# Kernel tuning notes

Hardware: AMD Instinct MI355X
Metric: run time of the kernel (lower is better)

## Reference

```python
"""Hybrid causal decoder trunk: DEPTH post-norm (DeepNorm) layers that interleave four token mixers.

Layer i uses mixer (i mod 4): 0 stick-breaking attention, 1 MoBA block-sparse attention,
2 sliding-window grouped-query attention with per-head sinks, 3 dilated sliding-window attention
(three dilation head groups combined by their softmax denominators).
Every mixer branch is gated Mamba-block style: its input projection also emits a gate z of the
branch width and the layer computes y = W_out(mixer(x) * silu(z)); then x <- LayerNorm(alpha*x + y).
Input x: (BATCH, SEQ, D_MODEL) float32. Output: (BATCH, SEQ, D_MODEL).
"""
import jax
import jax.numpy as jnp
from jax import lax
import numpy as np

D_MODEL = 1024
BATCH = 4
SEQ = 8192
DEPTH = 4

HEAD_DIM = 64
N_HEADS = D_MODEL // HEAD_DIM
D_INNER = N_HEADS * HEAD_DIM
N_MIXERS = 4
ROPE_THETA = 500000.0
ROT_DIM = HEAD_DIM // 4
Q_BLOCK = 128
LN_EPS = 1e-5
DN_ALPHA = (2.0 * DEPTH) ** 0.25
DN_BETA = (8.0 * DEPTH) ** -0.25
MOBA_BLOCK = 256
MOBA_TOPK = 3
MOBA_Q_CHUNK = 16
SWA_WINDOW = 128
SWA_KV_HEADS = 4
DILATED_GROUPS = ((128, 1), (512, 4), (2048, 16))

SB_IN = 4 * D_INNER
MOBA_IN = 4 * D_INNER
SWA_IN = 2 * D_INNER + 2 * SWA_KV_HEADS * HEAD_DIM
DIL_IN = (3 * len(DILATED_GROUPS) + 1) * D_INNER


def layer_norm(x, g, b):
    xf = x.astype(jnp.float32)
    mu = jnp.mean(xf, axis=-1, keepdims=True)
    var = jnp.mean(jnp.square(xf - mu), axis=-1, keepdims=True)
    return ((xf - mu) * lax.rsqrt(var + LN_EPS) * g + b).astype(x.dtype)


def split_cols(p, sizes):
    idx = [int(c) for c in np.cumsum(sizes)[:-1]]
    return jnp.split(p, idx, axis=-1)


def rope_tables(seq_len):
    pos = jnp.arange(seq_len, dtype=jnp.float32)
    inv = ROPE_THETA ** (-jnp.arange(0, ROT_DIM, 2, dtype=jnp.float32) / ROT_DIM)
    ang = pos[:, None] * inv[None, :]
    return jnp.cos(ang)[:, None, :], jnp.sin(ang)[:, None, :]


def partial_rope(x, cos, sin):
    half = ROT_DIM // 2
    x1 = x[..., :half].astype(jnp.float32)
    x2 = x[..., half:ROT_DIM].astype(jnp.float32)
    r1 = (x1 * cos - x2 * sin).astype(x.dtype)
    r2 = (x2 * cos + x1 * sin).astype(x.dtype)
    return jnp.concatenate([r1, r2, x[..., ROT_DIM:]], axis=-1)


def stick_breaking_attn(q, k, v):
    B, S, H, Dh = q.shape
    nb = S // Q_BLOCK
    scale = Dh ** -0.5
    qb = q.reshape(B, nb, Q_BLOCK, H, Dh).transpose(1, 0, 3, 2, 4)
    kt = k.transpose(0, 2, 1, 3)
    vt = v.transpose(0, 2, 1, 3)
    kpos = jnp.arange(S)

    def one_block(args):
        qi, bi = args
        tpos = bi * Q_BLOCK + jnp.arange(Q_BLOCK)
        before = kpos[None, :] < tpos[:, None]
        z = jnp.einsum('bhqd,bhsd->bhqs', qi, kt).astype(jnp.float32) * scale
        log_1m = jnp.where(before, jax.nn.log_sigmoid(-z), 0.0)
        between = lax.cumsum(log_1m, axis=3, reverse=True) - log_1m
        log_a = jnp.where(before, jax.nn.log_sigmoid(z) + between, -jnp.inf)
        return jnp.einsum('bhqs,bhsd->bhqd', jnp.exp(log_a).astype(vt.dtype), vt)

    out = lax.map(one_block, (qb, jnp.arange(nb)))
    return out.transpose(1, 0, 3, 2, 4).reshape(B, S, H, Dh)


def moba_attn(q, k, v):
    B, S, H, Dh = q.shape
    scale = Dh ** -0.5
    nkb = -(-S // MOBA_BLOCK)
    pad = nkb * MOBA_BLOCK - S
    qt = q.transpose(0, 2, 1, 3)
    kp = jnp.pad(k.transpose(0, 2, 1, 3), ((0, 0), (0, 0), (0, pad), (0, 0)))
    vp = jnp.pad(v.transpose(0, 2, 1, 3), ((0, 0), (0, 0), (0, pad), (0, 0)))
    kblk = kp.reshape(B, H, nkb, MOBA_BLOCK, Dh)
    vblk = vp.reshape(B, H, nkb, MOBA_BLOCK, Dh)
    k_mean = jnp.mean(kblk.astype(jnp.float32), axis=3)
    gate = jnp.einsum('bhsd,bhnd->bhsn', qt.astype(jnp.float32), k_mean)
    q_blk = jnp.arange(S) // MOBA_BLOCK
    fully_past = jnp.arange(nkb)[None, :] < q_blk[:, None]
    gate = jnp.where(fully_past, gate, -jnp.inf)
    topk = min(MOBA_TOPK, nkb)
    _, sel = lax.top_k(gate, topk)
    sel_ok = sel < q_blk[:, None]

    C = MOBA_Q_CHUNK
    nc = S // C
    n_sel = topk * MOBA_BLOCK
    q_c = qt.reshape(B, H, nc, C, Dh).transpose(2, 0, 1, 3, 4)
    sel_c = sel.reshape(B, H, nc, C, topk).transpose(2, 0, 1, 3, 4)
    ok_c = sel_ok.reshape(B, H, nc, C, topk).transpose(2, 0, 1, 3, 4)
    b_idx = jnp.arange(B)[:, None, None, None]
    h_idx = jnp.arange(H)[None, :, None, None]

    def one_chunk(args):
        qc, selc, okc, ci = args
        t = ci * C + jnp.arange(C)
        k_sel = kblk[b_idx, h_idx, selc]
        v_sel = vblk[b_idx, h_idx, selc]
        own = (ci * C) // MOBA_BLOCK * MOBA_BLOCK
        k_own = lax.dynamic_slice_in_dim(kp, own, MOBA_BLOCK, axis=2)
        v_own = lax.dynamic_slice_in_dim(vp, own, MOBA_BLOCK, axis=2)
        s_sel = jnp.einsum('bhqd,bhqnkd->bhqnk', qc, k_sel).astype(jnp.float32) * scale
        s_sel = jnp.where(okc[..., None], s_sel, -jnp.inf).reshape(B, H, C, n_sel)
        s_own = jnp.einsum('bhqd,bhkd->bhqk', qc, k_own).astype(jnp.float32) * scale
        s_own = jnp.where((own + jnp.arange(MOBA_BLOCK))[None, :] <= t[:, None], s_own, -jnp.inf)
        p = jax.nn.softmax(jnp.concatenate([s_sel, s_own], axis=-1), axis=-1).astype(v.dtype)
        o = jnp.einsum('bhqnk,bhqnkd->bhqd', p[..., :n_sel].reshape(B, H, C, topk, MOBA_BLOCK), v_sel)
        return o + jnp.einsum('bhqk,bhkd->bhqd', p[..., n_sel:], v_own)

    out = lax.map(one_chunk, (q_c, sel_c, ok_c, jnp.arange(nc)))
    return out.transpose(1, 0, 3, 2, 4).reshape(B, S, H, Dh)


def banded_attn(q, k, v, max_back, sink_logits=None):
    N, L, H, Dh = q.shape
    G = k.shape[2]
    R = H // G
    scale = Dh ** -0.5
    nb = -(-L // Q_BLOCK)
    Lp = nb * Q_BLOCK
    n_prev = -(-max_back // Q_BLOCK)
    span = (n_prev + 1) * Q_BLOCK
    qb = jnp.pad(q, ((0, 0), (0, Lp - L), (0, 0), (0, 0))).reshape(N, nb, Q_BLOCK, G, R, Dh)
    kv_pad = ((0, 0), (n_prev * Q_BLOCK, Lp - L), (0, 0), (0, 0))
    kp = jnp.pad(k, kv_pad)
    vp = jnp.pad(v, kv_pad)

    def band(t):
        return jnp.concatenate(
            [t[:, j * Q_BLOCK:j * Q_BLOCK + Lp].reshape(N, nb, Q_BLOCK, G, Dh) for j in range(n_prev + 1)],
            axis=2)

    kb = band(kp)
    vb = band(vp)
    s = jnp.einsum('nbqgrd,nbkgd->nbgrqk', qb, kb).astype(jnp.float32) * scale
    rel = jnp.arange(span) - n_prev * Q_BLOCK
    dist = jnp.arange(Q_BLOCK)[:, None] - rel[None, :]
    key_pos = (jnp.arange(nb) * Q_BLOCK)[:, None] + rel[None, :]
    valid = ((dist >= 0) & (dist <= max_back))[None] & (key_pos >= 0)[:, None, :]
    s = jnp.where(valid[None, :, None, None], s, -jnp.inf)
    m = jnp.max(s, axis=-1, keepdims=True)
    if sink_logits is not None:
        sink = sink_logits.astype(jnp.float32).reshape(1, 1, G, R, 1, 1)
        m = jnp.maximum(m, sink)
    e = jnp.exp(s - m)
    den = jnp.sum(e, axis=-1, keepdims=True)
    if sink_logits is not None:
        den = den + jnp.exp(sink - m)
    o = jnp.einsum('nbgrqk,nbkgd->nbqgrd', (e / den).astype(v.dtype), vb)
    lse = (m + jnp.log(den))[..., 0]
    o = o.reshape(N, Lp, H, Dh)[:, :L]
    lse = lse.transpose(0, 1, 4, 2, 3).reshape(N, Lp, H)[:, :L]
    return o, lse


def dilated_attn(q, k, v, window, dilation):
    B, S, H, Dh = q.shape
    L = S // dilation

    def to_streams(t):
        return t.reshape(B, L, dilation, H, Dh).transpose(0, 2, 1, 3, 4).reshape(B * dilation, L, H, Dh)

    o, lse = banded_attn(to_streams(q), to_streams(k), to_streams(v), window // dilation)
    o = o.reshape(B, dilation, L, H, Dh).transpose(0, 2, 1, 3, 4).reshape(B, S, H, Dh)
    lse = lse.reshape(B, dilation, L, H).transpose(0, 2, 1, 3).reshape(B, S, H)
    return o, lse


def stick_breaking_branch(h, w_in):
    B, S, _ = h.shape
    q, k, v, z = split_cols(h @ w_in, (D_INNER, D_INNER, D_INNER, D_INNER))
    shp = (B, S, N_HEADS, HEAD_DIM)
    y = stick_breaking_attn(q.reshape(shp), k.reshape(shp), v.reshape(shp))
    return y.reshape(B, S, D_INNER), z


def moba_branch(h, w_in, cos, sin):
    B, S, _ = h.shape
    q, k, v, z = split_cols(h @ w_in, (D_INNER, D_INNER, D_INNER, D_INNER))
    shp = (B, S, N_HEADS, HEAD_DIM)
    q = partial_rope(q.reshape(shp), cos, sin)
    k = partial_rope(k.reshape(shp), cos, sin)
    y = moba_attn(q, k, v.reshape(shp))
    return y.reshape(B, S, D_INNER), z


def swa_branch(h, w_in, sinks, cos, sin):
    B, S, _ = h.shape
    kvw = SWA_KV_HEADS * HEAD_DIM
    q, k, v, z = split_cols(h @ w_in, (D_INNER, kvw, kvw, D_INNER))
    q = partial_rope(q.reshape(B, S, N_HEADS, HEAD_DIM), cos, sin)
    k = partial_rope(k.reshape(B, S, SWA_KV_HEADS, HEAD_DIM), cos, sin)
    v = v.reshape(B, S, SWA_KV_HEADS, HEAD_DIM)
    y, _ = banded_attn(q, k, v, SWA_WINDOW - 1, sinks)
    return y.reshape(B, S, D_INNER), z


def dilated_branch(h, w_in, cos, sin):
    B, S, _ = h.shape
    n_g = len(DILATED_GROUPS)
    parts = split_cols(h @ w_in, (D_INNER,) * (3 * n_g + 1))
    z = parts[-1]
    shp = (B, S, N_HEADS, HEAD_DIM)
    outs = []
    lses = []
    for g, (window, dil) in enumerate(DILATED_GROUPS):
        q = partial_rope(parts[3 * g].reshape(shp), cos, sin)
        k = partial_rope(parts[3 * g + 1].reshape(shp), cos, sin)
        v = parts[3 * g + 2].reshape(shp)
        o, lse = dilated_attn(q, k, v, window, dil)
        outs.append(o)
        lses.append(lse)
    wts = jax.nn.softmax(jnp.stack(lses), axis=0)
    o_all = jnp.stack(outs)
    y = jnp.einsum('gbsh,gbshd->bshd', wts.astype(o_all.dtype), o_all)
    return y.reshape(B, S, D_INNER), z


def setup_inputs(seed: int = 0) -> dict:
    key = jax.random.key(seed)
    ks = jax.random.split(key, 20)

    def w(k, fan_in, fan_out, scale=1.0):
        return jax.random.normal(k, (fan_in, fan_out), jnp.float32) * (scale * fan_in ** -0.5)

    def gain(k):
        return 1.0 + 0.02 * jax.random.normal(k, (D_MODEL,), jnp.float32)

    def bias(k):
        return 0.02 * jax.random.normal(k, (D_MODEL,), jnp.float32)

    return {
        'x': jax.random.normal(ks[0], (BATCH, SEQ, D_MODEL), jnp.float32),
        'sb_w_in': w(ks[1], D_MODEL, SB_IN),
        'sb_w_out': w(ks[2], D_INNER, D_MODEL, DN_BETA),
        'ln0_g': gain(ks[3]),
        'ln0_b': bias(ks[4]),
        'moba_w_in': w(ks[5], D_MODEL, MOBA_IN),
        'moba_w_out': w(ks[6], D_INNER, D_MODEL, DN_BETA),
        'ln1_g': gain(ks[7]),
        'ln1_b': bias(ks[8]),
        'swa_w_in': w(ks[9], D_MODEL, SWA_IN),
        'swa_sinks': 0.5 * jax.random.normal(ks[10], (N_HEADS,), jnp.float32),
        'swa_w_out': w(ks[11], D_INNER, D_MODEL, DN_BETA),
        'ln2_g': gain(ks[12]),
        'ln2_b': bias(ks[13]),
        'dil_w_in': w(ks[14], D_MODEL, DIL_IN),
        'dil_w_out': w(ks[15], D_INNER, D_MODEL, DN_BETA),
        'ln3_g': gain(ks[16]),
        'ln3_b': bias(ks[17]),
    }


def reference(x, sb_w_in, sb_w_out, ln0_g, ln0_b, moba_w_in, moba_w_out, ln1_g, ln1_b,
              swa_w_in, swa_sinks, swa_w_out, ln2_g, ln2_b, dil_w_in, dil_w_out, ln3_g, ln3_b):
    S = x.shape[1]
    cos, sin = rope_tables(S)
    mixers = (
        lambda h: stick_breaking_branch(h, sb_w_in),
        lambda h: moba_branch(h, moba_w_in, cos, sin),
        lambda h: swa_branch(h, swa_w_in, swa_sinks, cos, sin),
        lambda h: dilated_branch(h, dil_w_in, cos, sin),
    )
    w_outs = (sb_w_out, moba_w_out, swa_w_out, dil_w_out)
    ln_gs = (ln0_g, ln1_g, ln2_g, ln3_g)
    ln_bs = (ln0_b, ln1_b, ln2_b, ln3_b)
    for i in range(DEPTH):
        m = i % N_MIXERS
        y, z = mixers[m](x)
        out = (y * jax.nn.silu(z)) @ w_outs[m]
        x = layer_norm(DN_ALPHA * x + out, ln_gs[m], ln_bs[m])
    return x
```

## Files before the change

### kernel.hip

```cpp
#include <hip/hip_runtime.h>
#include <hip/hip_cooperative_groups.h>
#include <cstdio>
#include <cstdint>
#include <cmath>
namespace cg = cooperative_groups;
namespace pg8 {
#define PG8_LAS __attribute__((address_space(3)))
typedef unsigned short bf16_t;
typedef short bf16x8 __attribute__((ext_vector_type(8)));
typedef float f32x4 __attribute__((ext_vector_type(4)));
typedef unsigned u32x4 __attribute__((ext_vector_type(4)));
typedef unsigned u32x2 __attribute__((ext_vector_type(2)));
constexpr int BM = 256, BK = 64, HALF = 128, HTB = HALF * BK * 2  , STAGE_BYTES = 8 * HTB, NXCD = 8, WGM = 8;

__host__ __device__ __forceinline__ int lds_byte(int r, int c) { const int st = (r >> 4) * 2 + (c >> 5), rr = r & 15, cc = c & 31, ob = rr * 64 + cc * 2; return st * 1024 + (ob ^ (((ob >> 9) & 1) << 5)); }
__host__ __device__ __forceinline__ void stage_rc(int b, int& R, int& C) { const int st = b / 1024, sb = b % 1024, swz = sb ^ (((sb >> 9) & 1) << 5); R = (st >> 1) * 16 + swz / 64; C = (st & 1) * 32 + (swz % 64) / 2; }
__host__ __device__ __forceinline__ int perm32(int rho) { const int n = rho >> 4, i = rho & 15; return 8 * (i >> 2) + 4 * n + (i & 3); }

struct Unit { int pm, pn; };
struct Gemm { const bf16_t* A; const bf16_t* Bt; int M, N, K; };

struct StaticOrder {
    int nM, nN, nwg, G, c;
    __host__ __device__ void init(int M, int N, int G_, int c_) { nM = M / BM; nN = N / BM; nwg = nM * nN; G = G_; c = c_; }
    __host__ __device__ bool next(int i, Unit& u) const {
        const long L = (long)i * G + c; if (L >= nwg) return false;
        int wgid = (int)L; { const int q = nwg / NXCD, r = nwg % NXCD, xcd = wgid % NXCD, off = wgid / NXCD; wgid = (xcd < r ? xcd * (q + 1) : r * (q + 1) + (xcd - r) * q) + off; }
        const int nig = WGM * nN, gid = wgid / nig, fm = gid * WGM, gsz = (nM - fm) < WGM ? (nM - fm) : WGM;
        u.pm = fm + ((wgid % nig) % gsz); u.pn = (wgid % nig) / gsz; return true;
    }
    __device__ __forceinline__ void a_ready(const Unit&) const {}
    __device__ __forceinline__ void done(const Unit&) const {}
};

__device__ __forceinline__ unsigned cvt_pk_bf16(float lo, float hi) { unsigned r; asm volatile("v_cvt_pk_bf16_f32 %0, %1, %2" : "=v"(r) : "v"(lo), "v"(hi)); return r; }
struct EpiIn {
    static constexpr bool PERM = true, AFTER_DRAIN = false;
    bf16_t* O; int ldc; int layer; const float* rope;
    const float* stats; const float* cs; const float* cb; int row_off;
    __device__ __forceinline__ void operator()(const f32x4 (&acc)[2][2][4][2], const Unit& u, int wr, int wc, int fr, int fq) const {
        const int colt = u.pn * BM;
        int kind;
        if (layer == 0) { const int part = colt >> 10; kind = part == 0 ? 3 : (part == 3 ? 4 : 0); }
        else if (layer == 1) { const int part = colt >> 10; kind = part == 0 ? 2 : (part == 1 ? 1 : (part == 3 ? 4 : 0)); }
        else if (layer == 2) { kind = colt < 1024 ? 2 : (colt == 1024 ? 1 : (colt == 1280 ? 0 : 4)); }
        else { const int part = colt >> 10; const int t3 = part % 3; kind = part == 9 ? 4 : (t3 == 0 ? 2 : (t3 == 1 ? 1 : 0)); }
        const bool rope_on = (kind == 1 || kind == 2) && ((wc & 1) == 0);
        const float sc = (kind == 2 || kind == 3) ? 0.125f : 1.0f;
        const int row0 = u.pm * BM + wr * 64 + fr, col0 = colt + wc * 32 + 8 * fq;
        const bool fold = stats != nullptr;
#pragma unroll
        for (int bj = 0; bj < 2; ++bj) {
            f32x4 cs0 = {0.f, 0.f, 0.f, 0.f}, cs1 = cs0, cb0 = cs0, cb1 = cs0;
            if (fold) { const float* cp = cs + col0 + bj * HALF; const float* bp = cb + col0 + bj * HALF; cs0 = *(const f32x4*)cp; cs1 = *(const f32x4*)(cp + 4); cb0 = *(const f32x4*)bp; cb1 = *(const f32x4*)(bp + 4); }
#pragma unroll
            for (int ai = 0; ai < 2; ++ai)
#pragma unroll
                for (int m = 0; m < 4; ++m) {
                    const int row = row0 + ai * HALF + m * 16;
                    f32x4 v0 = acc[ai][bj][m][0], v1 = acc[ai][bj][m][1];
                    if (fold) { const float s1 = stats[2 * (size_t)(row + row_off)], s2 = stats[2 * (size_t)(row + row_off) + 1]; const float mu = s1 * (1.f / 1024.f), var = s2 * (1.f / 1024.f) - mu * mu;
                        const float rstd = 1.f / sqrtf(var + 1e-5f); v0 = (v0 - cs0 * mu) * rstd + cb0; v1 = (v1 - cs1 * mu) * rstd + cb1; }
                    if (rope_on) {
                        const float* rp = rope + (size_t)(row & 8191) * 16; f32x4 c0 = *(const f32x4*)rp, c1 = *(const f32x4*)(rp + 4), s0 = *(const f32x4*)(rp + 8), s1 = *(const f32x4*)(rp + 12);
                        if (fq == 0) { s0 = -s0; s1 = -s1; } if (fq >= 2) { c0 = (f32x4){1.f, 1.f, 1.f, 1.f}; c1 = c0; s0 = (f32x4){0.f, 0.f, 0.f, 0.f}; s1 = s0; }
                        f32x4 o0, o1;
#pragma unroll
                        for (int e = 0; e < 4; ++e) { o0[e] = __shfl_xor(v0[e], 16); o1[e] = __shfl_xor(v1[e], 16); }
                        v0 = v0 * c0 + o0 * s0; v1 = v1 * c1 + o1 * s1;
                    }
                    v0 = v0 * sc; v1 = v1 * sc;
                    if (kind == 4) {
#pragma unroll
                        for (int e = 0; e < 4; ++e) { v0[e] = v0[e] * __builtin_amdgcn_rcpf(1.f + __builtin_amdgcn_exp2f(-1.4426950408889634f * v0[e])); v1[e] = v1[e] * __builtin_amdgcn_rcpf(1.f + __builtin_amdgcn_exp2f(-1.4426950408889634f * v1[e])); }
                    }
                    u32x4 w; w.x = cvt_pk_bf16(v0[0], v0[1]); w.y = cvt_pk_bf16(v0[2], v0[3]); w.z = cvt_pk_bf16(v1[0], v1[1]); w.w = cvt_pk_bf16(v1[2], v1[3]);
                    *(u32x4*)(O + (size_t)row * ldc + col0 + bj * HALF) = w;
                }
        }
    }
};
struct EpiOut {
    static constexpr bool PERM = false, AFTER_DRAIN = false;
    const float* X; float* T; float alpha; const float* st_prev; const float* gp; const float* bp; float* st_out; bf16_t* XNo;
    __device__ __forceinline__ void operator()(const f32x4 (&acc)[2][2][4][2], const Unit& u, int wr, int wc, int fr, int fq) const {
        const int row0 = u.pm * BM + wr * 64 + fr, col0 = u.pn * BM + wc * 32 + 4 * fq;
        const bool prev = st_prev != nullptr;
        f32x4 gv[2][2], bv[2][2];
#pragma unroll
        for (int bj = 0; bj < 2; ++bj)
#pragma unroll
            for (int n = 0; n < 2; ++n) { if (prev) { gv[bj][n] = *(const f32x4*)(gp + col0 + bj * HALF + 16 * n); bv[bj][n] = *(const f32x4*)(bp + col0 + bj * HALF + 16 * n); } else { gv[bj][n] = (f32x4){1.f, 1.f, 1.f, 1.f}; bv[bj][n] = (f32x4){0.f, 0.f, 0.f, 0.f}; } }
#pragma unroll
        for (int ai = 0; ai < 2; ++ai)
#pragma unroll
            for (int m = 0; m < 4; ++m) {
                const int row = row0 + ai * HALF + m * 16; const size_t ro = (size_t)row * 1024 + col0;
                float mu = 0.f, rstd = 1.f;
                if (prev) { const float s1 = st_prev[2 * (size_t)row], s2 = st_prev[2 * (size_t)row + 1]; mu = s1 * (1.f / 1024.f); rstd = 1.f / sqrtf(s2 * (1.f / 1024.f) - mu * mu + 1e-5f); }
                float a1 = 0.f, a2 = 0.f;
#pragma unroll
                for (int bj = 0; bj < 2; ++bj)
#pragma unroll
                    for (int n = 0; n < 2; ++n) { const size_t o = ro + bj * HALF + 16 * n; f32x4 x = *(const f32x4*)(X + o);
                        if (prev) x = (x - mu) * rstd * gv[bj][n] + bv[bj][n];
                        const f32x4 t = x * alpha + acc[ai][bj][m][n]; *(f32x4*)(T + o) = t;
                        if (st_out) { a1 += (t[0] + t[1]) + (t[2] + t[3]); a2 += (t[0] * t[0] + t[1] * t[1]) + (t[2] * t[2] + t[3] * t[3]);
                            u32x2 w; w.x = cvt_pk_bf16(t[0], t[1]); w.y = cvt_pk_bf16(t[2], t[3]); *(u32x2*)(XNo + o) = w; } }
                if (st_out) { a1 += __shfl_xor(a1, 16); a1 += __shfl_xor(a1, 32); a2 += __shfl_xor(a2, 16); a2 += __shfl_xor(a2, 32);
                    if (fq == 0) { __hip_atomic_fetch_add(st_out + 2 * (size_t)row, a1, __ATOMIC_RELAXED, __HIP_MEMORY_SCOPE_AGENT); __hip_atomic_fetch_add(st_out + 2 * (size_t)row + 1, a2, __ATOMIC_RELAXED, __HIP_MEMORY_SCOPE_AGENT); } }
            }
    }
};
template <class Epi, class Sched, bool ALIGN_EPI = false, bool SP2 = false>
__device__ __forceinline__ void gemm_phase(PG8_LAS unsigned char* lds, const Gemm g, const Sched& S, const Epi& E) {
    int tid_ = threadIdx.x; asm volatile("" : "+v"(tid_));
    const int tid = tid_, wid = __builtin_amdgcn_readfirstlane(tid >> 6), lane = tid & 63, wr = wid >> 2, wc = wid & 3, fr = lane & 15, fq = lane >> 4;
    const int K = g.K, nt = K / BK;
    unsigned voffA[2], voffB[2];
#pragma unroll
    for (int i = 0; i < 2; ++i) { int R, C; stage_rc(tid * 16 + i * 8192, R, C); const int Rb = Epi::PERM ? ((R & ~31) + perm32(R & 31)) : R;
        voffA[i] = (unsigned)(R * K + C) * 2u; voffB[i] = (unsigned)(Rb * K + C) * 2u; }
    const size_t kstep = (size_t)(BK * 2);
    const size_t hstep = (size_t)HALF * K * 2;
    const size_t tstep = 2 * hstep;
    const unsigned ldsw = (unsigned)wid * 1024u;
    const int aoff = lds_byte(wr * 64 + fr, fq * 8), boff = lds_byte(wc * 32 + fr, fq * 8);
#define PG8_SA(b, h) (((b) * 2 + (h)) * HTB)
#define PG8_SB(b, h) ((4 + (b) * 2 + (h)) * HTB)
#define PG8_STAGE(bufoff, gbase, voff) do { _Pragma("unroll") for (int _i = 0; _i < 2; ++_i) \
        __builtin_amdgcn_global_load_lds((const unsigned*)((const char*)(gbase) + (voff)[_i]), (PG8_LAS unsigned*)(lds + (bufoff) + ldsw + _i * 8192), 16, 0, 0); } while (0)
#define PG8_LDA(dst, b, h) do { _Pragma("unroll") for (int m = 0; m < 4; ++m) _Pragma("unroll") for (int k = 0; k < 2; ++k) dst[m][k] = *(const PG8_LAS bf16x8*)(lds + PG8_SA(b, h) + aoff + m * 2048 + k * 1024); } while (0)
#define PG8_LDB(dst, b, h) do { _Pragma("unroll") for (int n = 0; n < 2; ++n) _Pragma("unroll") for (int k = 0; k < 2; ++k) dst[n][k] = *(const PG8_LAS bf16x8*)(lds + PG8_SB(b, h) + boff + n * 2048 + k * 1024); } while (0)
#define PG8_MMA(ai, bj, At, Bt) do { __builtin_amdgcn_s_setprio(1); _Pragma("unroll") for (int m = 0; m < 4; ++m) _Pragma("unroll") for (int n = 0; n < 2; ++n) _Pragma("unroll") for (int k = 0; k < 2; ++k) \
        acc[ai][bj][m][n] = __builtin_amdgcn_mfma_f32_16x16x32_bf16(Bt[n][k], At[m][k], acc[ai][bj][m][n], 0, 0, 0); __builtin_amdgcn_s_setprio(0); } while (0)
#define PG8_WAIT_V(n) asm volatile("s_waitcnt vmcnt(" #n ")" ::: "memory")
#define PG8_WAIT_L(n) asm volatile("s_waitcnt lgkmcnt(" #n ")" ::: "memory")
#define PG8_BAR __builtin_amdgcn_s_barrier()
#define PG8_SCHED __builtin_amdgcn_sched_barrier(0)
    Unit cur, nxt; int ui = 0;
    if (!S.next(0, cur)) return;
    f32x4 acc[2][2][4][2];
#pragma unroll
    for (int a = 0; a < 2; ++a)
#pragma unroll
        for (int b = 0; b < 2; ++b)
#pragma unroll
            for (int m = 0; m < 4; ++m)
#pragma unroll
                for (int n = 0; n < 2; ++n) acc[a][b][m][n] = (f32x4){0.f, 0.f, 0.f, 0.f};
    bf16x8 At[4][2], B0[2][2], B1[2][2];
    const char* cA = (const char*)g.A + (size_t)cur.pm * tstep; const char* cB = (const char*)g.Bt + (size_t)cur.pn * tstep;
    S.a_ready(cur);
    if constexpr (SP2) {
        PG8_STAGE(PG8_SB(0, 0), cB, voffB); PG8_STAGE(PG8_SB(0, 1), cB + hstep, voffB); PG8_STAGE(PG8_SA(0, 0), cA, voffA); PG8_STAGE(PG8_SA(0, 1), cA + hstep, voffA);
        if (wr == 1) PG8_BAR;
        PG8_WAIT_V(2); PG8_BAR;
        PG8_STAGE(PG8_SB(1, 0), cB + kstep, voffB); PG8_STAGE(PG8_SA(1, 0), cA + kstep, voffA); PG8_STAGE(PG8_SB(1, 1), cB + hstep + kstep, voffB);
        PG8_WAIT_V(6); PG8_BAR;
    } else {
        PG8_STAGE(PG8_SB(0, 0), cB, voffB); PG8_STAGE(PG8_SA(0, 0), cA, voffA); PG8_STAGE(PG8_SB(0, 1), cB + hstep, voffB); PG8_STAGE(PG8_SA(0, 1), cA + hstep, voffA);
        if (wr == 1) PG8_BAR;
        PG8_WAIT_V(4); PG8_BAR;
        PG8_STAGE(PG8_SB(1, 0), cB + kstep, voffB); PG8_STAGE(PG8_SA(1, 0), cA + kstep, voffA); PG8_STAGE(PG8_SB(1, 1), cB + hstep + kstep, voffB);
        PG8_WAIT_V(6); PG8_BAR;
    }
    for (;;) {
        const bool has_next = S.next(ui + 1, nxt);
        const char* nA = has_next ? (const char*)g.A + (size_t)nxt.pm * tstep : cA; const char* nB = has_next ? (const char*)g.Bt + (size_t)nxt.pn * tstep : cB;
        for (int t = 0; t < nt; t += 2) {
            const bool last = (t == nt - 2);
            const char* a1 = cA + (size_t)(t + 1) * kstep;
            const char* a2 = last ? nA : cA + (size_t)(t + 2) * kstep; const char* b2 = last ? nB : cB + (size_t)(t + 2) * kstep;
            const char* a3 = a2 + kstep; const char* b3 = b2 + kstep;
            if (last && has_next) S.a_ready(nxt);
            if constexpr (SP2) {
            PG8_LDB(B0, 0, 0); PG8_LDB(B1, 0, 1); PG8_SCHED; PG8_LDA(At, 0, 0); PG8_STAGE(PG8_SA(1, 1), a1 + hstep, voffA);
            PG8_WAIT_V(8); PG8_WAIT_L(0); PG8_BAR; PG8_MMA(0, 0, At, B0); PG8_MMA(0, 1, At, B1); PG8_BAR; PG8_SCHED;
            PG8_LDA(At, 0, 1); PG8_STAGE(PG8_SB(0, 0), b2, voffB); PG8_STAGE(PG8_SB(0, 1), b2 + hstep, voffB); PG8_STAGE(PG8_SA(0, 0), a2, voffA);
            PG8_WAIT_V(8); PG8_WAIT_L(0); PG8_BAR; PG8_MMA(1, 0, At, B0); PG8_MMA(1, 1, At, B1); PG8_BAR; PG8_SCHED;
            PG8_LDB(B0, 1, 0); PG8_LDB(B1, 1, 1); PG8_SCHED; PG8_LDA(At, 1, 0); PG8_STAGE(PG8_SA(0, 1), a2 + hstep, voffA);
            PG8_WAIT_V(8); PG8_WAIT_L(0); PG8_BAR; PG8_MMA(0, 0, At, B0); PG8_MMA(0, 1, At, B1); PG8_BAR; PG8_SCHED;
            PG8_LDA(At, 1, 1); PG8_STAGE(PG8_SB(1, 0), b3, voffB); PG8_STAGE(PG8_SB(1, 1), b3 + hstep, voffB); PG8_STAGE(PG8_SA(1, 0), a3, voffA);
            PG8_WAIT_V(8); PG8_WAIT_L(0); PG8_BAR; PG8_MMA(1, 0, At, B0); PG8_MMA(1, 1, At, B1); PG8_BAR; PG8_SCHED;
            } else {
            PG8_LDB(B0, 0, 0); PG8_SCHED; PG8_LDA(At, 0, 0); PG8_STAGE(PG8_SA(1, 1), a1 + hstep, voffA);
            PG8_WAIT_L(8); PG8_BAR; PG8_WAIT_L(0); PG8_MMA(0, 0, At, B0); PG8_BAR; PG8_SCHED;
            PG8_LDB(B1, 0, 1); PG8_STAGE(PG8_SB(0, 0), b2, voffB);
            PG8_BAR; PG8_WAIT_L(0); PG8_MMA(0, 1, At, B1); PG8_BAR;
            PG8_LDA(At, 0, 1); PG8_STAGE(PG8_SA(0, 0), a2, voffA);
            PG8_BAR; PG8_WAIT_L(0); PG8_MMA(1, 0, At, B0); PG8_BAR; PG8_SCHED;
            PG8_STAGE(PG8_SB(0, 1), b2 + hstep, voffB);
            PG8_WAIT_V(6); PG8_BAR; PG8_MMA(1, 1, At, B1); PG8_BAR;
            PG8_LDB(B0, 1, 0); PG8_SCHED; PG8_LDA(At, 1, 0); PG8_STAGE(PG8_SA(0, 1), a2 + hstep, voffA);
            PG8_WAIT_L(8); PG8_BAR; PG8_WAIT_L(0); PG8_MMA(0, 0, At, B0); PG8_BAR; PG8_SCHED;
            PG8_LDB(B1, 1, 1); PG8_STAGE(PG8_SB(1, 0), b3, voffB);
            PG8_BAR; PG8_WAIT_L(0); PG8_MMA(0, 1, At, B1); PG8_BAR;
            PG8_LDA(At, 1, 1); PG8_STAGE(PG8_SA(1, 0), a3, voffA);
            PG8_BAR; PG8_WAIT_L(0); PG8_MMA(1, 0, At, B0); PG8_BAR; PG8_SCHED;
            PG8_STAGE(PG8_SB(1, 1), b3 + hstep, voffB);
            PG8_WAIT_V(6); PG8_BAR; PG8_MMA(1, 1, At, B1); PG8_BAR;
            }
        }
        if constexpr (ALIGN_EPI) { if (wr == 0) PG8_BAR; }
        if constexpr (!Epi::AFTER_DRAIN) { E(acc, cur, wr, wc, fr, fq); S.done(cur); }
        if (!has_next) break;
#pragma unroll
        for (int a = 0; a < 2; ++a)
#pragma unroll
            for (int b = 0; b < 2; ++b)
#pragma unroll
                for (int m = 0; m < 4; ++m)
#pragma unroll
                    for (int n = 0; n < 2; ++n) acc[a][b][m][n] = (f32x4){0.f, 0.f, 0.f, 0.f};
        cur = nxt; cA = nA; cB = nB; ++ui;
        if constexpr (ALIGN_EPI) { if (wr == 1) PG8_BAR; }
    }
    PG8_WAIT_V(0);
    if constexpr (!ALIGN_EPI) { if (wr == 0) PG8_BAR; }
    PG8_BAR;
    if constexpr (Epi::AFTER_DRAIN) { E.fused(acc, cur, wr, wc, fr, fq, lds, wid, lane); S.done(cur); }
#undef PG8_SA
#undef PG8_SB
#undef PG8_STAGE
#undef PG8_LDA
#undef PG8_LDB
#undef PG8_MMA
#undef PG8_WAIT_V
#undef PG8_WAIT_L
#undef PG8_BAR
#undef PG8_SCHED
}
}
#define LAS __attribute__((address_space(3)))
typedef unsigned short bf16_t;
typedef short bf16x8 __attribute__((ext_vector_type(8)));
typedef short s16x4 __attribute__((ext_vector_type(4)));
typedef float f32x4 __attribute__((ext_vector_type(4)));
typedef unsigned u32x4 __attribute__((ext_vector_type(4)));
typedef unsigned u32x2 __attribute__((ext_vector_type(2)));

constexpr int SEQ = 8192, NBATCH = 4, MTOK = NBATCH * SEQ, DM = 1024, NWAVES = 8;
constexpr float LOG2E = 1.4426950408889634f, LN2F = 0.6931471805599453f, LN_EPS = 1e-5f, DN_ALPHA = 1.681792830507429f;
constexpr size_t MiB = 1u << 20;
constexpr size_t WS_ROPE = 0, WS_KMH = 512 * 1024, WS_KML = 768 * 1024, WS_LSE = 1 * MiB;
constexpr size_t WS_WIN0 = 10 * MiB, WS_WIN1 = 18 * MiB, WS_WIN2 = 26 * MiB, WS_WIN3 = 31 * MiB, WS_WOUT = 51 * MiB;
constexpr size_t WS_XN = 59 * MiB, WS_YG = 123 * MiB, WS_QKV = 187 * MiB, WS_END = 507 * MiB;
constexpr int LDS_BYTES = 147456, RING_BYTES = 131072, MISC_OFF = RING_BYTES + 320;
constexpr size_t WS_BAR = 9 * MiB, BAR_BYTES = 1 * MiB, WS_STATS = WS_BAR + 16 * 1024, WS_CS = WS_BAR + 784 * 1024, WS_CB = WS_CS + 120 * 1024;
constexpr int CSLD = 10240;

__device__ __forceinline__ unsigned f2bf(float f) { unsigned u = __builtin_bit_cast(unsigned, f); return (u + 0x7fffu + ((u >> 16) & 1u)) >> 16; }
__device__ __forceinline__ unsigned pk2(float lo, float hi) { return pg8::cvt_pk_bf16(lo, hi); }
__device__ __forceinline__ float bf2f(unsigned short b) { return __builtin_bit_cast(float, (unsigned)b << 16); }
__device__ __forceinline__ float bflo(unsigned w) { return __builtin_bit_cast(float, w << 16); }
__device__ __forceinline__ float bfhi(unsigned w) { return __builtin_bit_cast(float, w & 0xffff0000u); }
__device__ __forceinline__ float wave_sum(float v) {
#pragma unroll
    for (int o = 1; o < 64; o <<= 1) v += __shfl_xor(v, o);
    return v;
}
__device__ __forceinline__ float fexp2(float x) { return __builtin_amdgcn_exp2f(x); }
__device__ __forceinline__ float flog2(float x) { return __builtin_amdgcn_logf(x); }

template <bool FOLD>
__device__ __forceinline__ void transpose_item(const float* W, int K, int N, bf16_t* WT, LAS float* scr, int item, int lane, const float* gp, const float* bp, float* cs, float* cb) {
    const int nblk = N / 32, kb = item / nblk, nb = item % nblk, k0 = 64 * kb, n0 = 32 * nb;
    float wv[32];
#pragma unroll
    for (int i = 0; i < 32; ++i) wv[i] = W[(size_t)(k0 + 2 * i + (lane >> 5)) * N + n0 + (lane & 31)];
    if (FOLD) { float cbp = 0.f;
#pragma unroll
        for (int i = 0; i < 32; ++i) { const int k = k0 + 2 * i + (lane >> 5); cbp += bp[k] * wv[i]; wv[i] *= gp[k]; }
        cbp += __shfl_xor(cbp, 32);
        if (lane < 32) __hip_atomic_fetch_add(cb + n0 + lane, cbp, __ATOMIC_RELAXED, __HIP_MEMORY_SCOPE_AGENT); }
#pragma unroll
    for (int i = 0; i < 32; ++i) scr[(2 * i + (lane >> 5)) * 33 + (lane & 31)] = wv[i];
    asm volatile("s_waitcnt lgkmcnt(0)" ::: "memory");
    const int c = lane & 7;
#pragma unroll
    for (int j = 0; j < 4; ++j) { const int n = (lane >> 3) + 8 * j; const LAS float* s = scr + (8 * c) * 33 + n;
        u32x4 o; o.x = pk2(s[0 * 33], s[1 * 33]); o.y = pk2(s[2 * 33], s[3 * 33]); o.z = pk2(s[4 * 33], s[5 * 33]); o.w = pk2(s[6 * 33], s[7 * 33]);
        *(u32x4*)(WT + (size_t)(n0 + n) * K + k0 + 8 * c) = o;
        if (FOLD) { float a = (bflo(o.x) + bfhi(o.x)) + (bflo(o.y) + bfhi(o.y)) + (bflo(o.z) + bfhi(o.z)) + (bflo(o.w) + bfhi(o.w));
            a += __shfl_xor(a, 1); a += __shfl_xor(a, 2); a += __shfl_xor(a, 4);
            if (c == 0) __hip_atomic_fetch_add(cs + n0 + n, a, __ATOMIC_RELAXED, __HIP_MEMORY_SCOPE_AGENT); } }
    asm volatile("s_waitcnt lgkmcnt(0)" ::: "memory");
}

constexpr int NQ = 2, QW = 16 * NQ, VROW = 144;
#define MFMA16(a, b, c) __builtin_amdgcn_mfma_f32_16x16x32_bf16((a), (b), (c), 0, 0, 0)
__device__ __forceinline__ bf16x8 ldg8(const bf16_t* p) { return *(const bf16x8*)p; }
__device__ __forceinline__ s16x4 vtr(const LAS char* p) { return __builtin_bit_cast(s16x4, __builtin_amdgcn_ds_read_tr16_b64_v4i16((LAS s16x4*)p)); }

__device__ __forceinline__ void load_kfrag(bf16x8 (&kf)[2][2], const bf16_t* Kh, int ld, int tok0, int tok1, int g) {
    const bf16_t* p0 = Kh + (size_t)tok0 * ld + 8 * g; const bf16_t* p1 = Kh + (size_t)tok1 * ld + 8 * g;
    kf[0][0] = ldg8(p0); kf[0][1] = ldg8(p0 + 32); kf[1][0] = ldg8(p1); kf[1][1] = ldg8(p1 + 32);
}
__device__ __forceinline__ void load_vraw(u32x4 (&vr)[4], const bf16_t* Vh, int ld, const int (&vtok)[4], int lane) {
#pragma unroll
    for (int i = 0; i < 4; ++i) vr[i] = *(const u32x4*)(Vh + (size_t)vtok[i] * ld + 8 * (lane & 7));
}
__device__ __forceinline__ void stage_v(LAS char* vst, const u32x4 (&vr)[4], int lane) {
    asm volatile("" ::: "memory");
#pragma unroll
    for (int i = 0; i < 4; ++i) *(LAS u32x4*)(vst + ((lane >> 3) + 8 * i) * VROW + (lane & 7) * 16) = vr[i];
    asm volatile("" ::: "memory");
}
__device__ __forceinline__ void read_vfrag(bf16x8 (&vf)[4], const LAS char* vst, int lane) {
    const int g = lane >> 4, i16 = lane & 15, q = i16 >> 2, p = i16 & 3;
    const LAS char* base = vst + (4 * g + q) * VROW + 8 * p;
#pragma unroll
    for (int dt = 0; dt < 4; ++dt) { const s16x4 lo = vtr(base + 32 * dt), hi = vtr(base + 16 * VROW + 32 * dt);
        vf[dt] = (bf16x8){lo[0], lo[1], lo[2], lo[3], hi[0], hi[1], hi[2], hi[3]}; }
    asm volatile("" ::: "memory");
}
__device__ __forceinline__ void qk_tiles(f32x4& s0, f32x4& s1, const bf16x8 (&kf)[2][2], const bf16x8 (&qf)[2]) {
    const f32x4 z = {0.f, 0.f, 0.f, 0.f};
    s0 = MFMA16(kf[0][0], qf[0], z); s0 = MFMA16(kf[0][1], qf[1], s0);
    s1 = MFMA16(kf[1][0], qf[0], z); s1 = MFMA16(kf[1][1], qf[1], s1);
}
__device__ __forceinline__ bf16x8 pack_p(const f32x4& p0, const f32x4& p1) {
    u32x4 w; w.x = pk2(p0[0], p0[1]); w.y = pk2(p0[2], p0[3]); w.z = pk2(p1[0], p1[1]); w.w = pk2(p1[2], p1[3]);
    return __builtin_bit_cast(bf16x8, w);
}
__device__ __forceinline__ void softmax_pv(f32x4 s0, f32x4 s1, float& m, float& l, f32x4 (&o)[4], const bf16x8 (&vf)[4]) {
    float mx = fmaxf(fmaxf(fmaxf(s0[0], s0[1]), fmaxf(s0[2], s0[3])), fmaxf(fmaxf(s1[0], s1[1]), fmaxf(s1[2], s1[3])));
    mx = fmaxf(mx, __shfl_xor(mx, 16)); mx = fmaxf(mx, __shfl_xor(mx, 32));
    const float mn = fmaxf(m, mx), al = fexp2(m - mn); m = mn;
    f32x4 p0, p1;
#pragma unroll
    for (int e = 0; e < 4; ++e) { p0[e] = fexp2(s0[e] - mn); p1[e] = fexp2(s1[e] - mn); }
    l = l * al + ((p0[0] + p0[1]) + (p0[2] + p0[3])) + ((p1[0] + p1[1]) + (p1[2] + p1[3]));
    const bf16x8 pf = pack_p(p0, p1);
#pragma unroll
    for (int dt = 0; dt < 4; ++dt) { o[dt] = o[dt] * al; o[dt] = MFMA16(vf[dt], pf, o[dt]); }
}
__device__ __forceinline__ void store_gated(const f32x4 (&o)[4], float inv, const bf16_t* zrow, bf16_t* yrow, int g) {
#pragma unroll
    for (int dt = 0; dt < 4; ++dt) { const u32x2 zz = *(const u32x2*)(zrow + 16 * dt + 4 * g);
        u32x2 w; w.x = pk2(o[dt][0] * inv * bflo(zz.x), o[dt][1] * inv * bfhi(zz.x)); w.y = pk2(o[dt][2] * inv * bflo(zz.y), o[dt][3] * inv * bfhi(zz.y));
        *(u32x2*)(yrow + 16 * dt + 4 * g) = w; }
}

__device__ __forceinline__ void sb_unit(const bf16_t* QKV, bf16_t* YG, int b, int h, int t0, LAS char* vst, int lane) {
    constexpr int ld = 4096;
    const int g = lane >> 4, ql = lane & 15;
    const bf16_t* Qh = QKV + h * 64; const bf16_t* Kh = QKV + 1024 + h * 64; const bf16_t* Vh = QKV + 2048 + h * 64; const bf16_t* Zh = QKV + 3072 + h * 64;
    const int rb = b * SEQ;
    bf16x8 qf[NQ][2]; f32x4 o[NQ][4]; float carry[NQ];
#pragma unroll
    for (int nq = 0; nq < NQ; ++nq) { const bf16_t* qp = Qh + (size_t)(rb + t0 + 16 * nq + ql) * ld + 8 * g; qf[nq][0] = ldg8(qp); qf[nq][1] = ldg8(qp + 32); carry[nq] = 0.f;
#pragma unroll
        for (int dt = 0; dt < 4; ++dt) o[nq][dt] = (f32x4){0.f, 0.f, 0.f, 0.f}; }
    bf16x8 kfn[2][2]; u32x4 vrn[4];
    { const int kb = t0 + QW - 32; int vt[4];
#pragma unroll
      for (int i = 0; i < 4; ++i) vt[i] = rb + kb + (lane >> 3) + 8 * i;
      load_kfrag(kfn, Kh, ld, rb + kb + ql, rb + kb + 16 + ql, g); load_vraw(vrn, Vh, ld, vt, lane); }
    for (int kb = t0 + QW - 32; kb >= 0; kb -= 32) {
        bf16x8 kf[2][2]; bf16x8 vf[4];
#pragma unroll
        for (int a = 0; a < 2; ++a)
#pragma unroll
            for (int c = 0; c < 2; ++c) kf[a][c] = kfn[a][c];
        stage_v(vst, vrn, lane);
        if (kb >= 32) { const int kn = kb - 32; int vt[4];
#pragma unroll
            for (int i = 0; i < 4; ++i) vt[i] = rb + kn + (lane >> 3) + 8 * i;
            load_kfrag(kfn, Kh, ld, rb + kn + ql, rb + kn + 16 + ql, g); load_vraw(vrn, Vh, ld, vt, lane); }
        read_vfrag(vf, vst, lane);
        bool alldone = true;
#pragma unroll
        for (int nq = 0; nq < NQ; ++nq) {
            const int t = t0 + 16 * nq + ql;
            if (kb >= t0 + 16 * nq + 16) continue;
            f32x4 z[2]; qk_tiles(z[0], z[1], kf, qf[nq]);
            f32x4 L[2], lb[2]; bool valid[2][4];
#pragma unroll
            for (int T = 0; T < 2; ++T)
#pragma unroll
                for (int e = 0; e < 4; ++e) { const float zz = z[T][e]; const int key = kb + 16 * T + 4 * g + e; valid[T][e] = key < t;
                    const float sp = fmaxf(zz, 0.f) + LN2F * flog2(1.f + fexp2(-LOG2E * fabsf(zz)));
                    L[T][e] = valid[T][e] ? -sp : 0.f; lb[T][e] = zz - sp; }
            float ex[2][4], G[2], TT[2];
#pragma unroll
            for (int T = 0; T < 2; ++T) { ex[T][3] = 0.f; ex[T][2] = L[T][3]; ex[T][1] = L[T][3] + L[T][2]; ex[T][0] = ex[T][1] + L[T][1]; const float tot = ex[T][0] + L[T][0];
                const float a1 = __shfl_down(tot, 16), a2 = __shfl_down(tot, 32), a3 = __shfl_down(tot, 48);
                G[T] = (g < 3 ? a1 : 0.f) + (g < 2 ? a2 : 0.f) + (g < 1 ? a3 : 0.f);
                TT[T] = __shfl(G[T] + tot, ql); }
            f32x4 p[2];
#pragma unroll
            for (int e = 0; e < 4; ++e) { const float b1 = carry[nq] + G[1] + ex[1][e], b0 = carry[nq] + TT[1] + G[0] + ex[0][e];
                p[1][e] = valid[1][e] ? fexp2(LOG2E * (lb[1][e] + b1)) : 0.f; p[0][e] = valid[0][e] ? fexp2(LOG2E * (lb[0][e] + b0)) : 0.f; }
            carry[nq] += TT[1] + TT[0];
            const bf16x8 pf = pack_p(p[0], p[1]);
#pragma unroll
            for (int dt = 0; dt < 4; ++dt) o[nq][dt] = MFMA16(vf[dt], pf, o[nq][dt]);
        }
#pragma unroll
        for (int nq = 0; nq < NQ; ++nq) alldone = alldone && (carry[nq] < -110.f);
        if (__all(alldone)) break;
    }
#pragma unroll
    for (int nq = 0; nq < NQ; ++nq) { const size_t row = (size_t)(rb + t0 + 16 * nq + ql); store_gated(o[nq], 1.f, Zh + row * ld, YG + row * DM + h * 64, g); }
}

template <int MODE>
__device__ __forceinline__ void band_unit(const bf16_t* Qh, const bf16_t* Kh, const bf16_t* Vh, int ld, int rowbase, int dil, int L, int i0, int max_back, float sink2, bool has_sink,
                                          const bf16_t* Zh, bf16_t* Yh, int yld, size_t yrow_off, float* lse, int h, LAS char* vst, int lane) {
    const int g = lane >> 4, ql = lane & 15;
    bf16x8 qf[NQ][2]; f32x4 o[NQ][4]; float m[NQ], l[NQ];
#pragma unroll
    for (int nq = 0; nq < NQ; ++nq) { const bf16_t* qp = Qh + (size_t)(rowbase + (i0 + 16 * nq + ql) * dil) * ld + 8 * g; qf[nq][0] = ldg8(qp); qf[nq][1] = ldg8(qp + 32);
        m[nq] = has_sink ? sink2 : -1e30f; l[nq] = (has_sink && g == 0) ? 1.f : 0.f;
#pragma unroll
        for (int dt = 0; dt < 4; ++dt) o[nq][dt] = (f32x4){0.f, 0.f, 0.f, 0.f}; }
    int kstart = i0 - 128; if (kstart < 0) kstart = 0;
    bf16x8 kfn[2][2]; u32x4 vrn[4];
#define BAND_PREFETCH(kb_) do { const int kb__ = (kb_); int vt[4]; \
        _Pragma("unroll") for (int i = 0; i < 4; ++i) { int kk = kb__ + (lane >> 3) + 8 * i; kk = kk > L - 1 ? L - 1 : kk; vt[i] = rowbase + kk * dil; } \
        int k0 = kb__ + ql, k1 = kb__ + 16 + ql; k0 = k0 > L - 1 ? L - 1 : k0; k1 = k1 > L - 1 ? L - 1 : k1; \
        load_kfrag(kfn, Kh, ld, rowbase + k0 * dil, rowbase + k1 * dil, g); load_vraw(vrn, Vh, ld, vt, lane); } while (0)
    BAND_PREFETCH(kstart);
    for (int kb = kstart; kb < i0 + QW; kb += 32) {
        bf16x8 kf[2][2]; bf16x8 vf[4];
#pragma unroll
        for (int a = 0; a < 2; ++a)
#pragma unroll
            for (int c = 0; c < 2; ++c) kf[a][c] = kfn[a][c];
        stage_v(vst, vrn, lane);
        if (kb + 32 < i0 + QW) BAND_PREFETCH(kb + 32);
        read_vfrag(vf, vst, lane);
#pragma unroll
        for (int nq = 0; nq < NQ; ++nq) {
            const int qlo = i0 + 16 * nq;
            if (kb > qlo + 15 || kb + 31 < qlo - max_back) continue;
            const int qi = qlo + ql;
            f32x4 s[2]; qk_tiles(s[0], s[1], kf, qf[nq]);
#pragma unroll
            for (int T = 0; T < 2; ++T)
#pragma unroll
                for (int e = 0; e < 4; ++e) { const int dist = qi - (kb + 16 * T + 4 * g + e); s[T][e] = (dist >= 0 && dist <= max_back) ? s[T][e] * LOG2E : -__builtin_inff(); }
            softmax_pv(s[0], s[1], m[nq], l[nq], o[nq], vf);
        }
    }
#undef BAND_PREFETCH
#pragma unroll
    for (int nq = 0; nq < NQ; ++nq) {
        float lt = l[nq]; lt += __shfl_xor(lt, 16); lt += __shfl_xor(lt, 32);
        const float inv = 1.f / lt; const int tok = rowbase + (i0 + 16 * nq + ql) * dil;
        if (MODE == 0) store_gated(o[nq], inv, Zh + (size_t)tok * ld, Yh + ((size_t)tok + yrow_off) * yld, g);
        else {
            bf16_t* op = Yh + (size_t)tok * yld;
#pragma unroll
            for (int dt = 0; dt < 4; ++dt) { u32x2 w; w.x = pk2(o[nq][dt][0] * inv, o[nq][dt][1] * inv); w.y = pk2(o[nq][dt][2] * inv, o[nq][dt][3] * inv); *(u32x2*)(op + 16 * dt + 4 * g) = w; }
            if (g == 0) lse[(size_t)tok * 16 + h] = (m[nq] + flog2(lt)) * LN2F;
        }
    }
}

constexpr int BL_KIMG = 0, BL_VIMG = 384 * VROW;
template <int MODE>
__device__ __forceinline__ void band_lds_phase(bf16_t* QKV, bf16_t* YG, float* LSE, const float* sinks, LAS unsigned char* lds, int G, int tid) {
    const int lane = tid & 63, wave = __builtin_amdgcn_readfirstlane(tid >> 6), g = lane >> 4, ql = lane & 15;
    LAS char* Kimg = (LAS char*)lds + BL_KIMG; LAS char* Vimg = (LAS char*)lds + BL_VIMG;
    constexpr int NUNITS = MODE == 0 ? NBATCH * 4 * (SEQ / 64) : 3 * 1024;
    constexpr int ld = MODE == 0 ? 2560 : 10240, QSPAN = MODE == 0 ? 64 : 256, max_back = MODE == 0 ? 127 : 128;
    u32x4 pre[12]; bf16x8 qn[2][2];
#define BL_DECODE(U_) \
    int d_dil, d_i0, d_rowbase, d_h0; const bf16_t* d_K; \
    if (MODE == 0) { const int chunk = (U_) & 127, bk = (U_) >> 7; d_dil = 1; d_i0 = chunk * 64; d_rowbase = (bk >> 2) * SEQ; d_h0 = (bk & 3) * 4; d_K = QKV + 1024 + (bk & 3) * 64; } \
    else { const int grp = (U_) >> 10, v = (U_) & 1023; d_dil = grp == 0 ? 1 : (grp == 1 ? 4 : 16); const int nch = (SEQ / 256) / d_dil; const int chunk = v % nch, rest = v / nch; d_h0 = rest & 15; const int s = rest >> 4; \
        d_rowbase = (s / d_dil) * SEQ + (s % d_dil); d_i0 = chunk * 256; d_K = QKV + (size_t)(3 * grp + 1) * 1024 + d_h0 * 64; } \
    const int d_kw0 = d_i0 >= 128 ? d_i0 - 128 : 0, d_nrows = d_i0 + QSPAN - d_kw0; const bf16_t* d_V = d_K + (MODE == 0 ? 256 : 1024);
#define BL_LOAD(U_) do { BL_DECODE(U_) \
        const unsigned voff = (unsigned)(((tid >> 3) * d_dil * ld + 8 * (tid & 7)) * 2); const size_t cstride = (size_t)64 * d_dil * ld * 2; \
        const char* kbp = (const char*)(d_K + (size_t)(d_rowbase + d_kw0 * d_dil) * ld); const char* vbp = (const char*)(d_V + (size_t)(d_rowbase + d_kw0 * d_dil) * ld); \
        _Pragma("unroll") for (int c = 0; c < 6; ++c) { if (64 * c < d_nrows) { pre[c] = *(const u32x4*)(kbp + c * cstride + voff); pre[6 + c] = *(const u32x4*)(vbp + c * cstride + voff); } } \
        { const int h_ = MODE == 0 ? d_h0 + (wave & 3) : d_h0, q0_ = MODE == 0 ? d_i0 + 32 * (wave >> 2) : d_i0 + 32 * wave; const bf16_t* Qh_ = MODE == 0 ? QKV + h_ * 64 : d_K - 1024; \
          _Pragma("unroll") for (int nq = 0; nq < 2; ++nq) { const bf16_t* qp = Qh_ + (size_t)(d_rowbase + (q0_ + 16 * nq + ql) * d_dil) * ld + 8 * g; qn[nq][0] = ldg8(qp); qn[nq][1] = ldg8(qp + 32); } } } while (0)
    int U = (int)blockIdx.x;
    if (U < NUNITS) BL_LOAD(U);
    for (; U < NUNITS; U += G) {
        BL_DECODE(U)
        __syncthreads();
        { LAS char* kw = Kimg + (tid >> 3) * VROW + (tid & 7) * 16; LAS char* vw = Vimg + (tid >> 3) * VROW + (tid & 7) * 16;
#pragma unroll
          for (int c = 0; c < 6; ++c) { if (64 * c < d_nrows) { *(LAS u32x4*)(kw + c * 64 * VROW) = pre[c]; *(LAS u32x4*)(vw + c * 64 * VROW) = pre[6 + c]; } } }
        __syncthreads();
        bf16x8 qf[2][2];
#pragma unroll
        for (int nq = 0; nq < 2; ++nq) { qf[nq][0] = qn[nq][0]; qf[nq][1] = qn[nq][1]; }
        if (U + G < NUNITS) BL_LOAD(U + G);
        const int h = MODE == 0 ? d_h0 + (wave & 3) : d_h0, q0 = MODE == 0 ? d_i0 + 32 * (wave >> 2) : d_i0 + 32 * wave;
        const bf16_t* Qh = MODE == 0 ? QKV + h * 64 : d_K - 1024;
        f32x4 o[2][4]; float m[2], l[2];
        const float sink2 = MODE == 0 ? sinks[h] * LOG2E : 0.f;
#pragma unroll
        for (int nq = 0; nq < 2; ++nq) {
            m[nq] = MODE == 0 ? sink2 : -1e30f; l[nq] = (MODE == 0 && g == 0) ? 1.f : 0.f;
#pragma unroll
            for (int dt = 0; dt < 4; ++dt) o[nq][dt] = (f32x4){0.f, 0.f, 0.f, 0.f}; }
        const int kstart = q0 >= 128 ? q0 - 128 : 0;
        const int i16q = ql >> 2, i16p = ql & 3;
        for (int kb = kstart; kb < q0 + 32; kb += 32) {
            const int kr = kb - d_kw0;
            bf16x8 kf[2][2], vf[4];
#pragma unroll
            for (int T = 0; T < 2; ++T) { const LAS char* kp = Kimg + (kr + 16 * T + ql) * VROW + 16 * g; kf[T][0] = *(const LAS bf16x8*)kp; kf[T][1] = *(const LAS bf16x8*)(kp + 64); }
            { const LAS char* vb = Vimg + (kr + 4 * g + i16q) * VROW + 8 * i16p;
#pragma unroll
              for (int dt = 0; dt < 4; ++dt) { const s16x4 lo = vtr(vb + 32 * dt), hi = vtr(vb + 16 * VROW + 32 * dt); vf[dt] = (bf16x8){lo[0], lo[1], lo[2], lo[3], hi[0], hi[1], hi[2], hi[3]}; } }
#pragma unroll
            for (int nq = 0; nq < 2; ++nq) {
                const int qlo = q0 + 16 * nq;
                if (kb > qlo + 15 || kb + 31 < qlo - max_back) continue;
                const int qi = qlo + ql;
                f32x4 s[2]; qk_tiles(s[0], s[1], kf, qf[nq]);
#pragma unroll
                for (int T = 0; T < 2; ++T)
#pragma unroll
                    for (int e = 0; e < 4; ++e) { const int dist = qi - (kb + 16 * T + 4 * g + e); s[T][e] = (dist >= 0 && dist <= max_back) ? s[T][e] * LOG2E : -__builtin_inff(); }
                softmax_pv(s[0], s[1], m[nq], l[nq], o[nq], vf);
            }
        }
#pragma unroll
        for (int nq = 0; nq < 2; ++nq) {
            float lt = l[nq]; lt += __shfl_xor(lt, 16); lt += __shfl_xor(lt, 32);
            const float inv = 1.f / lt; const int tok = d_rowbase + (q0 + 16 * nq + ql) * d_dil;
            if (MODE == 0) store_gated(o[nq], inv, QKV + (size_t)tok * ld + 1536 + h * 64, YG + (size_t)tok * DM + h * 64, g);
            else {
                bf16_t* op = (bf16_t*)Qh + (size_t)tok * ld;
#pragma unroll
                for (int dt = 0; dt < 4; ++dt) { u32x2 w; w.x = pk2(o[nq][dt][0] * inv, o[nq][dt][1] * inv); w.y = pk2(o[nq][dt][2] * inv, o[nq][dt][3] * inv); *(u32x2*)(op + 16 * dt + 4 * g) = w; }
                if (g == 0) LSE[(size_t)((U >> 10) * 16384 + tok) * 16 + h] = (m[nq] + flog2(lt)) * LN2F;
            }
        }
    }
    __syncthreads();
#undef BL_DECODE
#undef BL_LOAD
}

__device__ __forceinline__ void moba_own_unit(const bf16_t* QKV, const bf16_t* KMH, const bf16_t* KML, bf16_t* YG, float* LSE0, unsigned* SEL, int b, int h, int t0, LAS char* vst, int lane) {
    constexpr int ld = 4096;
    const int g = lane >> 4, ql = lane & 15;
    const bf16_t* Qh = QKV + h * 64; const bf16_t* Kh = QKV + 1024 + h * 64; const bf16_t* Vh = QKV + 2048 + h * 64;
    const int rb = b * SEQ, QB = t0 >> 8;
    bf16x8 qf[NQ][2]; f32x4 o[NQ][4]; float m[NQ], l[NQ];
#pragma unroll
    for (int nq = 0; nq < NQ; ++nq) { const bf16_t* qp = Qh + (size_t)(rb + t0 + 16 * nq + ql) * ld + 8 * g; qf[nq][0] = ldg8(qp); qf[nq][1] = ldg8(qp + 32); m[nq] = -1e30f; l[nq] = 0.f;
#pragma unroll
        for (int dt = 0; dt < 4; ++dt) o[nq][dt] = (f32x4){0.f, 0.f, 0.f, 0.f}; }
    {
        const bf16_t* kmh = KMH + (size_t)((b * 16 + h) * 32) * 64; const bf16_t* kml = KML + (size_t)((b * 16 + h) * 32) * 64;
        bf16x8 ah[2][2], al[2][2];
#pragma unroll
        for (int T = 0; T < 2; ++T)
#pragma unroll
            for (int ks = 0; ks < 2; ++ks) { ah[T][ks] = ldg8(kmh + (16 * T + ql) * 64 + 32 * ks + 8 * g); al[T][ks] = ldg8(kml + (16 * T + ql) * 64 + 32 * ks + 8 * g); }
#pragma unroll
        for (int nq = 0; nq < NQ; ++nq) {
            f32x4 gt[2];
#pragma unroll
            for (int T = 0; T < 2; ++T) { f32x4 a = {0.f, 0.f, 0.f, 0.f}; a = MFMA16(al[T][0], qf[nq][0], a); a = MFMA16(al[T][1], qf[nq][1], a); a = MFMA16(ah[T][0], qf[nq][0], a); a = MFMA16(ah[T][1], qf[nq][1], a); gt[T] = a; }
            float gv[8];
#pragma unroll
            for (int T = 0; T < 2; ++T)
#pragma unroll
                for (int e = 0; e < 4; ++e) gv[4 * T + e] = (16 * T + 4 * g + e) < QB ? gt[T][e] : -__builtin_inff();
            unsigned s = 0u;
#pragma unroll
            for (int r = 0; r < 3; ++r) {
                float bv = -__builtin_inff(); int bi = 64;
#pragma unroll
                for (int c = 0; c < 8; ++c) { const int idx = 16 * (c >> 2) + 4 * g + (c & 3); if (gv[c] > bv) { bv = gv[c]; bi = idx; } }
#pragma unroll
                for (int off = 16; off < 64; off <<= 1) { const float ov = __shfl_xor(bv, off); const int oi = __shfl_xor(bi, off); if (ov > bv || (ov == bv && oi < bi)) { bv = ov; bi = oi; } }
                if (bi < 32) { s |= 1u << bi;
#pragma unroll
                    for (int c = 0; c < 8; ++c) { const int idx = 16 * (c >> 2) + 4 * g + (c & 3); if (idx == bi) gv[c] = -__builtin_inff(); } }
            }
            if (g == 0) SEL[(size_t)(b * 16 + h) * SEQ + t0 + 16 * nq + ql] = s;
        }
    }
    const int kend = t0 + QW;
    bf16x8 kfn[2][2]; u32x4 vrn[4];
#define MOBA_PREFETCH(kb_) do { const int kb__ = rb + (kb_); int vt[4]; \
        _Pragma("unroll") for (int i = 0; i < 4; ++i) vt[i] = kb__ + (lane >> 3) + 8 * i; \
        load_kfrag(kfn, Kh, ld, kb__ + ql, kb__ + 16 + ql, g); load_vraw(vrn, Vh, ld, vt, lane); } while (0)
    MOBA_PREFETCH(QB * 256);
    for (int kb = QB * 256; kb < kend; kb += 32) {
        bf16x8 kf[2][2]; bf16x8 vf[4];
#pragma unroll
        for (int a = 0; a < 2; ++a)
#pragma unroll
            for (int c = 0; c < 2; ++c) kf[a][c] = kfn[a][c];
        stage_v(vst, vrn, lane);
        if (kb + 32 < kend) MOBA_PREFETCH(kb + 32);
        read_vfrag(vf, vst, lane);
#pragma unroll
        for (int nq = 0; nq < NQ; ++nq) {
            if (kb > t0 + 16 * nq + 15) continue;
            const int t = t0 + 16 * nq + ql;
            f32x4 s[2]; qk_tiles(s[0], s[1], kf, qf[nq]);
#pragma unroll
            for (int T = 0; T < 2; ++T)
#pragma unroll
                for (int e = 0; e < 4; ++e) { const int key = kb + 16 * T + 4 * g + e; s[T][e] = (key <= t) ? s[T][e] * LOG2E : -__builtin_inff(); }
            softmax_pv(s[0], s[1], m[nq], l[nq], o[nq], vf);
        }
    }
#undef MOBA_PREFETCH
#pragma unroll
    for (int nq = 0; nq < NQ; ++nq) { float lt = l[nq]; lt += __shfl_xor(lt, 16); lt += __shfl_xor(lt, 32);
        const float inv = 1.f / lt; const size_t row = (size_t)(rb + t0 + 16 * nq + ql); bf16_t* op = YG + row * DM + h * 64;
#pragma unroll
        for (int dt = 0; dt < 4; ++dt) { u32x2 w; w.x = pk2(o[nq][dt][0] * inv, o[nq][dt][1] * inv); w.y = pk2(o[nq][dt][2] * inv, o[nq][dt][3] * inv); *(u32x2*)(op + 16 * dt + 4 * g) = w; }
        if (g == 0) LSE0[row * 16 + h] = (m[nq] + flog2(lt)) * LN2F; }
}

constexpr int MR_KIMG = 0, MR_VIMG = 36864, MR_LIST = 73728, MR_CNT = 73728 + 32768;
__device__ __forceinline__ void moba_routed_unit(const bf16_t* QKV, const unsigned* SEL, bf16_t* YG, float* LSE0, bf16_t* PA, float* LSEA, bf16_t* PB, float* LSEB,
                                                 int b, int h, int j, LAS unsigned char* lds, int tid) {
    constexpr int ld = 4096;
    const int lane = tid & 63, wave = __builtin_amdgcn_readfirstlane(tid >> 6), g = lane >> 4, ql = lane & 15;
    LAS char* Kimg = (LAS char*)lds + MR_KIMG; LAS char* Vimg = (LAS char*)lds + MR_VIMG; LAS unsigned* list = (LAS unsigned*)(lds + MR_LIST); LAS unsigned* cnt = (LAS unsigned*)(lds + MR_CNT);
    __syncthreads();
    if (tid == 0) *cnt = 0u;
    const int rb = b * SEQ + j * 256;
#pragma unroll
    for (int i = 0; i < 4; ++i) { const int chunk = tid + 512 * i, row = chunk >> 3, c = chunk & 7; const bf16_t* src = QKV + (size_t)(rb + row) * ld + h * 64 + 8 * c;
        *(LAS u32x4*)(Kimg + row * VROW + c * 16) = *(const u32x4*)(src + 1024); *(LAS u32x4*)(Vimg + row * VROW + c * 16) = *(const u32x4*)(src + 2048); }
    __syncthreads();
    const unsigned* selp = SEL + (size_t)(b * 16 + h) * SEQ;
    {
        unsigned mks[16];
#pragma unroll
        for (int i = 0; i < 16; ++i) { const int tb = (j + 1) * 256 + wave * 64 + 512 * i; mks[i] = tb < SEQ ? selp[tb + lane] : 0u; }
#pragma unroll
        for (int i = 0; i < 16; ++i) { const int tb = (j + 1) * 256 + wave * 64 + 512 * i; if (tb >= SEQ) break;
            const unsigned mk = mks[i]; const bool hit = (mk >> j) & 1u;
            const unsigned long long bal = __ballot(hit); const unsigned nh = (unsigned)__popcll(bal);
            unsigned base = 0u; if (lane == 0 && nh) base = __hip_atomic_fetch_add(cnt, nh, __ATOMIC_RELAXED, __HIP_MEMORY_SCOPE_WORKGROUP);
            base = (unsigned)__builtin_amdgcn_readfirstlane((int)base);
            if (hit) { const unsigned rank = __builtin_popcount(mk & ((1u << j) - 1u)); const unsigned pos = base + (unsigned)__popcll(bal & ((1ull << lane) - 1ull)); list[pos] = (unsigned)(tb + lane) | (rank << 16); } }
    }
    __syncthreads();
    const int n = (int)*cnt, ntiles = (n + 15) >> 4;
    unsigned e_n = 0u; bool valid_n = false; bf16x8 q0n = {0, 0, 0, 0, 0, 0, 0, 0}, q1n = q0n; u32x2 ovn[4]; float oldn = 0.f;
#pragma unroll
    for (int dt = 0; dt < 4; ++dt) ovn[dt] = (u32x2){0u, 0u};
#define MR_FETCH(tile_) do { const int idx_ = 16 * (tile_) + ql; valid_n = idx_ < n; e_n = list[valid_n ? idx_ : n - 1]; const size_t row_ = (size_t)(b * SEQ + (int)(e_n & 0xffffu)); \
        const bf16_t* qp_ = QKV + row_ * ld + h * 64 + 8 * g; q0n = ldg8(qp_); q1n = ldg8(qp_ + 32); \
        if (valid_n && (e_n >> 16) == 0u) { oldn = LSE0[row_ * 16 + h]; const bf16_t* op_ = YG + row_ * DM + h * 64 + 4 * g; \
            _Pragma("unroll") for (int dt = 0; dt < 4; ++dt) ovn[dt] = *(const u32x2*)(op_ + 16 * dt); } } while (0)
    if (wave < ntiles) MR_FETCH(wave);
    for (int tile = wave; tile < ntiles; tile += NWAVES) {
        const bool valid = valid_n; const unsigned e = e_n; const int t = (int)(e & 0xffffu), rank = (int)(e >> 16);
        const size_t row = (size_t)(b * SEQ + t);
        const bf16x8 q0 = q0n, q1 = q1n; const float old = oldn; u32x2 ov[4];
#pragma unroll
        for (int dt = 0; dt < 4; ++dt) ov[dt] = ovn[dt];
        if (tile + NWAVES < ntiles) MR_FETCH(tile + NWAVES);
        f32x4 s[16]; float mx = -1e30f;
#pragma unroll
        for (int T = 0; T < 16; ++T) { const LAS char* kp = Kimg + (16 * T + ql) * VROW + 16 * g; const bf16x8 a0 = *(const LAS bf16x8*)kp, a1 = *(const LAS bf16x8*)(kp + 64);
            f32x4 a = {0.f, 0.f, 0.f, 0.f}; a = MFMA16(a0, q0, a); a = MFMA16(a1, q1, a); s[T] = a * LOG2E; mx = fmaxf(mx, fmaxf(fmaxf(s[T][0], s[T][1]), fmaxf(s[T][2], s[T][3]))); }
        mx = fmaxf(mx, __shfl_xor(mx, 16)); mx = fmaxf(mx, __shfl_xor(mx, 32));
        float l = 0.f; f32x4 o[4];
#pragma unroll
        for (int dt = 0; dt < 4; ++dt) o[dt] = (f32x4){0.f, 0.f, 0.f, 0.f};
        const int i16q = ql >> 2, i16p = ql & 3;
#pragma unroll
        for (int k8 = 0; k8 < 8; ++k8) { f32x4 p0, p1;
#pragma unroll
            for (int c = 0; c < 4; ++c) { p0[c] = fexp2(s[2 * k8][c] - mx); p1[c] = fexp2(s[2 * k8 + 1][c] - mx); }
            l += ((p0[0] + p0[1]) + (p0[2] + p0[3])) + ((p1[0] + p1[1]) + (p1[2] + p1[3]));
            const bf16x8 pf = pack_p(p0, p1);
            const LAS char* vb = Vimg + (32 * k8 + 4 * g + i16q) * VROW + 8 * i16p;
#pragma unroll
            for (int dt = 0; dt < 4; ++dt) { const s16x4 lo = vtr(vb + 32 * dt), hi = vtr(vb + 16 * VROW + 32 * dt);
                const bf16x8 vf = (bf16x8){lo[0], lo[1], lo[2], lo[3], hi[0], hi[1], hi[2], hi[3]}; o[dt] = MFMA16(vf, pf, o[dt]); } }
        l += __shfl_xor(l, 16); l += __shfl_xor(l, 32);
        const float inv = 1.f / l, lse = (mx + flog2(l)) * LN2F;
        if (valid) {
            if (rank == 0) {
                const float mm = fmaxf(old, lse); const float wo = fexp2((old - mm) * LOG2E), wn = fexp2((lse - mm) * LOG2E); const float i2 = 1.f / (wo + wn);
                const float co = wo * i2, cn = wn * i2 * inv; bf16_t* op = YG + row * DM + h * 64;
#pragma unroll
                for (int dt = 0; dt < 4; ++dt) {
                    u32x2 w; w.x = pk2(co * bflo(ov[dt].x) + cn * o[dt][0], co * bfhi(ov[dt].x) + cn * o[dt][1]); w.y = pk2(co * bflo(ov[dt].y) + cn * o[dt][2], co * bfhi(ov[dt].y) + cn * o[dt][3]); *(u32x2*)(op + 16 * dt + 4 * g) = w; }
                if (g == 0) LSE0[row * 16 + h] = mm + flog2(wo + wn) * LN2F;
            } else {
                bf16_t* op = (rank == 1 ? PA : PB) + row * DM + h * 64; float* lp = (rank == 1 ? LSEA : LSEB);
#pragma unroll
                for (int dt = 0; dt < 4; ++dt) { u32x2 w; w.x = pk2(o[dt][0] * inv, o[dt][1] * inv); w.y = pk2(o[dt][2] * inv, o[dt][3] * inv); *(u32x2*)(op + 16 * dt + 4 * g) = w; }
                if (g == 0) lp[row * 16 + h] = lse;
            }
        }
    }
#undef MR_FETCH
}

#define XB_TMO      128
#define XB_XCNT(j)  (256  + 64 * (j))
#define XB_XSUB(j)  (1280 + 64 * (j))
#define XB_XGEN(j)  (2304 + 64 * (j))
#define XB_TOP      3328
#define XB_TOPGEN   3392
#define XCD_BAR_WORDS 3456
#define XB_SPIN_CAP (1u << 18)

__device__ __forceinline__ unsigned xb_ld(unsigned* p)              { return __hip_atomic_load(p, __ATOMIC_RELAXED, __HIP_MEMORY_SCOPE_AGENT); }
__device__ __forceinline__ unsigned xb_add(unsigned* p, unsigned v) { return __hip_atomic_fetch_add(p, v, __ATOMIC_RELAXED, __HIP_MEMORY_SCOPE_AGENT); }
__device__ __forceinline__ unsigned xb_xcc_id() { return (unsigned)__builtin_amdgcn_s_getreg((3 << 11) | 20) & 0xFu; }
#define XB_SPIN(cond, bar) do { unsigned _sp = 0; while (cond) { __builtin_amdgcn_s_sleep(1); \
    if ((++_sp & 255u) == 0u) { if (xb_ld(&(bar)[XB_TMO])) break; if (_sp > XB_SPIN_CAP) { atomicAdd(&(bar)[XB_TMO], 1u); break; } } } } while (0)

struct XcdBarrier {
    unsigned* bar; unsigned x;
    volatile LAS unsigned* st;
};

__device__ __forceinline__ XcdBarrier xcd_barrier_post(unsigned* bar, volatile LAS unsigned* st) {
    XcdBarrier b; b.bar = bar; b.x = xb_xcc_id(); b.st = st;
    if (threadIdx.x == 0) (void)xb_add(&bar[XB_XCNT(b.x)], 1u);
    return b;
}
__device__ __forceinline__ void xcd_barrier_complete(unsigned* bar, unsigned x, unsigned& nloc, unsigned& nx) {
    const unsigned G = gridDim.x * gridDim.y * gridDim.z;
    unsigned sum, cnt, mine, sp = 0u;
    for (;;) {
        sum = 0u; cnt = 0u; mine = 0u;
#pragma unroll
        for (unsigned j = 0; j < 16; ++j) { const unsigned c = xb_ld(&bar[XB_XCNT(j)]); sum += c; cnt += (c > 0u) ? 1u : 0u; mine = (j == x) ? c : mine; }
        if (sum == G) break;
        __builtin_amdgcn_s_sleep(1);
        if ((++sp & 255u) == 0u) { if (xb_ld(&bar[XB_TMO])) break; if (sp > XB_SPIN_CAP) { atomicAdd(&bar[XB_TMO], 1u); break; } }
    }
    nloc = mine > 0u ? mine : 1u; nx = cnt > 0u ? cnt : 1u;
}

__device__ __forceinline__ void xcd_barrier(const XcdBarrier& b) {
    asm volatile("s_waitcnt vmcnt(0)" ::: "memory");
    __syncthreads();
    if (threadIdx.x == 0) {
        unsigned* bar = b.bar;
        __builtin_amdgcn_s_waitcnt(0);
        unsigned nloc = b.st[0], nx = b.st[1];
        if (nloc == 0u) { xcd_barrier_complete(bar, b.x, nloc, nx); b.st[0] = nloc; b.st[1] = nx; }
        const unsigned old = xb_add(&bar[XB_XSUB(b.x)], 1u);
        const unsigned gen = old / nloc;
        if (old + 1u == (gen + 1u) * nloc) {
            __builtin_amdgcn_fence(__ATOMIC_RELEASE, "agent");
            asm volatile("s_waitcnt vmcnt(0)" ::: "memory");
            const unsigned og = xb_add(&bar[XB_TOP], 1u);
            const unsigned tg = og / nx;
            if (og + 1u == (tg + 1u) * nx) xb_add(&bar[XB_TOPGEN], 1u);
            else XB_SPIN(xb_ld(&bar[XB_TOPGEN]) == tg, bar);
            __builtin_amdgcn_fence(__ATOMIC_ACQUIRE, "agent");
            xb_add(&bar[XB_XGEN(b.x)], 1u);
            asm volatile("s_waitcnt vmcnt(0)" ::: "memory");
        } else {
            XB_SPIN(xb_ld(&bar[XB_XGEN(b.x)]) == gen, bar);
            __builtin_amdgcn_fence(__ATOMIC_ACQUIRE, "agent");
            asm volatile("s_waitcnt vmcnt(0)" ::: "memory");
        }
    }
    __syncthreads();
}

struct Args { const float* in[18]; float* out; unsigned char* ws; int ph_lo, ph_hi; };
constexpr int N_PHASES = 24;

__global__ void __launch_bounds__(NWAVES * 64, 2) hybrid_fwd(Args args) {
    extern __shared__ __attribute__((aligned(16))) unsigned char lds[];
    cg::grid_group grid = cg::this_grid();
    LAS unsigned char* ldsl = (LAS unsigned char*)lds;
    const int tid = threadIdx.x, lane = tid & 63, wave = __builtin_amdgcn_readfirstlane(tid >> 6);
    const int G = gridDim.x, gw = blockIdx.x * NWAVES + wave, NGW = G * NWAVES;
    unsigned char* ws = args.ws;
    float* rope = (float*)(ws + WS_ROPE);
    bf16_t* KMH = (bf16_t*)(ws + WS_KMH); bf16_t* KML = (bf16_t*)(ws + WS_KML); float* LSE0 = (float*)(ws + WS_LSE); float* LSEA = (float*)(ws + WS_LSE + 2 * MiB); float* LSEB = (float*)(ws + WS_LSE + 4 * MiB); unsigned* SEL = (unsigned*)(ws + WS_LSE + 6 * MiB);
    bf16_t* WIN[4] = {(bf16_t*)(ws + WS_WIN0), (bf16_t*)(ws + WS_WIN1), (bf16_t*)(ws + WS_WIN2), (bf16_t*)(ws + WS_WIN3)};
    bf16_t* WOUT = (bf16_t*)(ws + WS_WOUT);
    bf16_t* XN = (bf16_t*)(ws + WS_XN); bf16_t* YG = (bf16_t*)(ws + WS_YG); bf16_t* QKV = (bf16_t*)(ws + WS_QKV); bf16_t* PA = (bf16_t*)(ws + WS_QKV + 256 * MiB); bf16_t* PB = XN;
    float* X = args.out;
    LAS char* vst = (LAS char*)(ldsl + wave * 16384);
    const int lo = args.ph_lo, hi = args.ph_hi;
#define IN(k) (lo <= (k) && (k) < hi)
    if (tid < 64) ((LAS unsigned*)(ldsl + MISC_OFF))[tid] = 0u;
    __syncthreads();
    (void)xcd_barrier_post((unsigned*)(ws + WS_BAR), (volatile LAS unsigned*)(ldsl + MISC_OFF) + 8);
    int ph = 0;
#define PH_IF if (IN(ph))
#define PH_END do { if (IN(ph) && IN(ph + 1)) { if (ph == 0) grid.sync(); else { XcdBarrier bar_; { unsigned* bp_ = (unsigned*)(args.ws + WS_BAR); asm volatile("" : "+s"(bp_)); bar_.bar = bp_; } bar_.x = xb_xcc_id(); bar_.st = (volatile LAS unsigned*)(ldsl + MISC_OFF) + 8; xcd_barrier(bar_); } } ++ph; } while (0)

    PH_IF {
        LAS float* scr = (LAS float*)(ldsl + wave * 16384);
        const int n_in[4] = {4096, 4096, 2560, 10240}; const int w_in_idx[4] = {1, 5, 9, 14}; const int w_out_idx[4] = {2, 6, 11, 15};
#pragma unroll
        for (int mi = 0; mi < 8; ++mi) {
            const int N = mi < 4 ? n_in[mi] : 1024; const int items = 16 * (N / 32);
            const float* W = mi < 4 ? args.in[w_in_idx[mi]] : args.in[w_out_idx[mi - 4]];
            bf16_t* WT = mi < 4 ? WIN[mi] : WOUT + (size_t)(mi - 4) * 1024 * 1024;
            if (mi >= 1 && mi <= 3) { const int gi[4] = {0, 3, 7, 12}; const float* gp = args.in[gi[mi]]; const float* bp = args.in[gi[mi] + 1];
                float* cs = (float*)(ws + WS_CS) + (mi - 1) * CSLD; float* cb = (float*)(ws + WS_CB) + (mi - 1) * CSLD;
                for (int it = gw; it < items; it += NGW) transpose_item<true>(W, 1024, N, WT, scr, it, lane, gp, bp, cs, cb); }
            else for (int it = gw; it < items; it += NGW) transpose_item<false>(W, 1024, N, WT, scr, it, lane, nullptr, nullptr, nullptr, nullptr);
        }
        const int gt = blockIdx.x * (NWAVES * 64) + tid, NGT = G * NWAVES * 64;
        for (int idx = gt; idx < SEQ * 8; idx += NGT) { const int pos = idx >> 3, i = idx & 7;
            const float inv = (float)pow(500000.0, -(double)i / 8.0); const float ang = (float)pos * inv;
            double sn, cs; sincos((double)ang, &sn, &cs); rope[pos * 16 + i] = (float)cs; rope[pos * 16 + 8 + i] = (float)sn; }
        const float* x = args.in[0];
        for (size_t idx = gt; idx < (size_t)MTOK * DM / 8; idx += (size_t)NGT * 4) {
            f32x4 a[4], c[4];
#pragma unroll
            for (int r = 0; r < 4; ++r) { if (idx + (size_t)r * NGT < (size_t)MTOK * DM / 8) { a[r] = *(const f32x4*)(x + (idx + (size_t)r * NGT) * 8); c[r] = *(const f32x4*)(x + (idx + (size_t)r * NGT) * 8 + 4); } }
#pragma unroll
            for (int r = 0; r < 4; ++r) if (idx + (size_t)r * NGT < (size_t)MTOK * DM / 8) { u32x4 w; w.x = pk2(a[r][0], a[r][1]); w.y = pk2(a[r][2], a[r][3]); w.z = pk2(c[r][0], c[r][1]); w.w = pk2(c[r][2], c[r][3]); *(u32x4*)(XN + (idx + (size_t)r * NGT) * 8) = w; } }
    }
    PH_END;

#define GEMM_IN(layer_, A_, Mrows_, N_, rowoff_) do { pg8::Gemm gg{(A_), WIN[layer_], (Mrows_), (N_), DM}; pg8::StaticOrder S; S.init((Mrows_), (N_), G, (int)blockIdx.x); \
        pg8::EpiIn E{QKV, (N_), (layer_), rope, (layer_) == 0 ? nullptr : (const float*)(ws + WS_STATS) + (size_t)((layer_) - 1) * MTOK * 2, (const float*)(ws + WS_CS) + ((layer_) - 1) * CSLD, (const float*)(ws + WS_CB) + ((layer_) - 1) * CSLD, (rowoff_)}; \
        pg8::gemm_phase<pg8::EpiIn, pg8::StaticOrder, true, true>(ldsl, gg, S, E); } while (0)
#define GEMM_OUT(layer_, Xsrc_, gidx_) do { pg8::Gemm gg{YG, WOUT + (size_t)(layer_) * 1024 * 1024, MTOK, DM, DM}; pg8::StaticOrder S; S.init(MTOK, DM, G, (int)blockIdx.x); \
        pg8::EpiOut E{(Xsrc_), X, DN_ALPHA, (layer_) == 0 ? nullptr : (const float*)(ws + WS_STATS) + (size_t)((layer_) - 1) * MTOK * 2, args.in[gidx_], args.in[(gidx_) + 1], \
                      (layer_) == 3 ? nullptr : (float*)(ws + WS_STATS) + (size_t)(layer_) * MTOK * 2, XN}; \
        pg8::gemm_phase<pg8::EpiOut, pg8::StaticOrder, true, true>(ldsl, gg, S, E); } while (0)
#define LN_PHASE(gidx_, bidx_, write_xn_) do { const float* gp = args.in[gidx_]; const float* bp = args.in[bidx_]; \
        f32x4 gv[4], bv[4]; _Pragma("unroll") for (int jj = 0; jj < 4; ++jj) { gv[jj] = *(const f32x4*)(gp + 4 * lane + 256 * jj); bv[jj] = *(const f32x4*)(bp + 4 * lane + 256 * jj); } \
        for (int r = gw; r < MTOK; r += NGW) { float* xr = X + (size_t)r * DM + 4 * lane; f32x4 v[4]; float s = 0.f; \
            _Pragma("unroll") for (int jj = 0; jj < 4; ++jj) { v[jj] = *(const f32x4*)(xr + 256 * jj); s += (v[jj][0] + v[jj][1]) + (v[jj][2] + v[jj][3]); } \
            const float mean = wave_sum(s) * (1.f / DM); float s2 = 0.f; \
            _Pragma("unroll") for (int jj = 0; jj < 4; ++jj) { v[jj] = v[jj] - mean; s2 += (v[jj][0] * v[jj][0] + v[jj][1] * v[jj][1]) + (v[jj][2] * v[jj][2] + v[jj][3] * v[jj][3]); } \
            const float rstd = 1.f / sqrtf(wave_sum(s2) * (1.f / DM) + LN_EPS); \
            _Pragma("unroll") for (int jj = 0; jj < 4; ++jj) { v[jj] = v[jj] * rstd * gv[jj] + bv[jj]; *(f32x4*)(xr + 256 * jj) = v[jj]; \
                if (write_xn_) { u32x2 w; w.x = pk2(v[jj][0], v[jj][1]); w.y = pk2(v[jj][2], v[jj][3]); *(u32x2*)(XN + (size_t)r * DM + 4 * lane + 256 * jj) = w; } } } } while (0)

    PH_IF GEMM_IN(0, XN, MTOK, 4096, 0);
    PH_END;
    PH_IF { for (int u = gw; u < NBATCH * 16 * (SEQ / QW); u += NGW) { const int bh = u & 63, q64 = u >> 6; sb_unit(QKV, YG, bh >> 4, bh & 15, q64 * QW, vst, lane); } }
    PH_END;
    PH_IF GEMM_OUT(0, args.in[0], 3);
    PH_END;
    PH_IF GEMM_IN(1, XN, MTOK, 4096, 0);
    PH_END;
    PH_IF {
        for (int u = gw; u < NBATCH * 16 * 32; u += NGW) { const int j = u & 31, bh = u >> 5, b = bh >> 4, h = bh & 15;
            const bf16_t* kp = QKV + (size_t)(b * SEQ + j * 256 + (lane >> 3)) * 4096 + 1024 + h * 64 + 8 * (lane & 7);
            float a[8] = {0.f, 0.f, 0.f, 0.f, 0.f, 0.f, 0.f, 0.f};
#pragma unroll 4
            for (int i = 0; i < 32; ++i) { const u32x4 w = *(const u32x4*)(kp + (size_t)(8 * i) * 4096);
                a[0] += bflo(w.x); a[1] += bfhi(w.x); a[2] += bflo(w.y); a[3] += bfhi(w.y); a[4] += bflo(w.z); a[5] += bfhi(w.z); a[6] += bflo(w.w); a[7] += bfhi(w.w); }
#pragma unroll
            for (int e = 0; e < 8; ++e) { a[e] += __shfl_xor(a[e], 8); a[e] += __shfl_xor(a[e], 16); a[e] += __shfl_xor(a[e], 32); a[e] *= (1.f / 256.f); }
            if (lane < 8) { unsigned hh[8], ll[8];
#pragma unroll
                for (int e = 0; e < 8; ++e) { hh[e] = f2bf(a[e]); ll[e] = f2bf(a[e] - __builtin_bit_cast(float, hh[e] << 16)); }
                u32x4 wh, wl; wh.x = hh[0] | (hh[1] << 16); wh.y = hh[2] | (hh[3] << 16); wh.z = hh[4] | (hh[5] << 16); wh.w = hh[6] | (hh[7] << 16);
                wl.x = ll[0] | (ll[1] << 16); wl.y = ll[2] | (ll[3] << 16); wl.z = ll[4] | (ll[5] << 16); wl.w = ll[6] | (ll[7] << 16);
                *(u32x4*)(KMH + (size_t)u * 64 + 8 * lane) = wh; *(u32x4*)(KML + (size_t)u * 64 + 8 * lane) = wl; }
        }
    }
    PH_END;
    PH_IF {
        for (int u = gw; u < NBATCH * 16 * (SEQ / QW); u += NGW) { const int bh = u & 63; int q64 = u >> 6; if ((q64 >> 5) & 1) q64 = (q64 & ~31) + 31 - (q64 & 31);
            moba_own_unit(QKV, KMH, KML, YG, LSE0, SEL, bh >> 4, bh & 15, q64 * QW, vst, lane); }
    }
    PH_END;
    PH_IF {
        const int c = (int)blockIdx.x;
        for (int k = 0;; ++k) { const int U = k * G + ((k & 1) ? (G - 1 - c) : c); if (k * G >= 31 * 64) break; if (U >= 31 * 64) continue;
            const int j = U >> 6, bh = U & 63; moba_routed_unit(QKV, SEL, YG, LSE0, PA, LSEA, PB, LSEB, bh >> 4, bh & 15, j, ldsl, tid); }
        __syncthreads();
    }
    PH_END;
    PH_IF {
        const int gt = blockIdx.x * (NWAVES * 64) + tid, NGT = G * NWAVES * 64;
        for (int idx = gt; idx < MTOK * 128; idx += NGT) { const int row = idx >> 7, c8 = (idx & 127) * 8, h = c8 >> 6, b = row >> 13, t = row & (SEQ - 1);
            const int nsel = __builtin_popcount(SEL[(size_t)(b * 16 + h) * SEQ + t]);
            const float l0 = LSE0[(size_t)row * 16 + h], l1 = nsel >= 2 ? LSEA[(size_t)row * 16 + h] : -__builtin_inff(), l2 = nsel >= 3 ? LSEB[(size_t)row * 16 + h] : -__builtin_inff();
            const float mx = fmaxf(l0, fmaxf(l1, l2)); float w0 = fexp2((l0 - mx) * LOG2E), w1 = fexp2((l1 - mx) * LOG2E), w2 = fexp2((l2 - mx) * LOG2E);
            const float inv = 1.f / (w0 + w1 + w2); w0 *= inv; w1 *= inv; w2 *= inv;
            const size_t off = (size_t)row * DM + c8; const u32x4 zero = {0u, 0u, 0u, 0u};
            const u32x4 a = *(const u32x4*)(YG + off), bq = nsel >= 2 ? *(const u32x4*)(PA + off) : zero, cq = nsel >= 3 ? *(const u32x4*)(PB + off) : zero, z = *(const u32x4*)(QKV + (size_t)row * 4096 + 3072 + c8);
            u32x4 w;
            w.x = pk2((w0 * bflo(a.x) + w1 * bflo(bq.x) + w2 * bflo(cq.x)) * bflo(z.x), (w0 * bfhi(a.x) + w1 * bfhi(bq.x) + w2 * bfhi(cq.x)) * bfhi(z.x));
            w.y = pk2((w0 * bflo(a.y) + w1 * bflo(bq.y) + w2 * bflo(cq.y)) * bflo(z.y), (w0 * bfhi(a.y) + w1 * bfhi(bq.y) + w2 * bfhi(cq.y)) * bfhi(z.y));
            w.z = pk2((w0 * bflo(a.z) + w1 * bflo(bq.z) + w2 * bflo(cq.z)) * bflo(z.z), (w0 * bfhi(a.z) + w1 * bfhi(bq.z) + w2 * bfhi(cq.z)) * bfhi(z.z));
            w.w = pk2((w0 * bflo(a.w) + w1 * bflo(bq.w) + w2 * bflo(cq.w)) * bflo(z.w), (w0 * bfhi(a.w) + w1 * bfhi(bq.w) + w2 * bfhi(cq.w)) * bfhi(z.w));
            *(u32x4*)(YG + off) = w; }
    }
    PH_END;
    PH_IF GEMM_OUT(1, X, 3);
    PH_END;
    PH_IF GEMM_IN(2, XN, MTOK, 2560, 0);
    PH_END;
    PH_IF {
        band_lds_phase<0>(QKV, YG, nullptr, args.in[10], ldsl, G, tid);
    }
    PH_END;
    PH_IF GEMM_OUT(2, X, 7);
    PH_END;
#pragma unroll 1
    for (int half = 0; half < 2; ++half) {
        PH_IF GEMM_IN(3, XN + (size_t)half * 16384 * DM, 16384, 10240, half * 16384);
        PH_END;
        PH_IF {
            band_lds_phase<1>(QKV, YG, LSE0, nullptr, ldsl, G, tid);
        }
        PH_END;
        PH_IF {
            const int gt = blockIdx.x * (NWAVES * 64) + tid, NGT = G * NWAVES * 64;
            for (int idx = gt; idx < 16384 * 128; idx += NGT) { const int row = idx >> 7, c8 = (idx & 127) * 8, h = c8 >> 6;
                const float l0 = LSE0[(size_t)row * 16 + h], l1 = LSE0[(size_t)(16384 + row) * 16 + h], l2 = LSE0[(size_t)(32768 + row) * 16 + h];
                const float mx = fmaxf(l0, fmaxf(l1, l2)); float w0 = fexp2((l0 - mx) * LOG2E), w1 = fexp2((l1 - mx) * LOG2E), w2 = fexp2((l2 - mx) * LOG2E);
                const float inv = 1.f / (w0 + w1 + w2); w0 *= inv; w1 *= inv; w2 *= inv;
                const bf16_t* rp = QKV + (size_t)row * 10240 + c8;
                const u32x4 a = *(const u32x4*)rp, bq = *(const u32x4*)(rp + 3072), cq = *(const u32x4*)(rp + 6144), z = *(const u32x4*)(rp + 9216);
                u32x4 w;
                w.x = pk2((w0 * bflo(a.x) + w1 * bflo(bq.x) + w2 * bflo(cq.x)) * bflo(z.x), (w0 * bfhi(a.x) + w1 * bfhi(bq.x) + w2 * bfhi(cq.x)) * bfhi(z.x));
                w.y = pk2((w0 * bflo(a.y) + w1 * bflo(bq.y) + w2 * bflo(cq.y)) * bflo(z.y), (w0 * bfhi(a.y) + w1 * bfhi(bq.y) + w2 * bfhi(cq.y)) * bfhi(z.y));
                w.z = pk2((w0 * bflo(a.z) + w1 * bflo(bq.z) + w2 * bflo(cq.z)) * bflo(z.z), (w0 * bfhi(a.z) + w1 * bfhi(bq.z) + w2 * bfhi(cq.z)) * bfhi(z.z));
                w.w = pk2((w0 * bflo(a.w) + w1 * bflo(bq.w) + w2 * bflo(cq.w)) * bflo(z.w), (w0 * bfhi(a.w) + w1 * bfhi(bq.w) + w2 * bfhi(cq.w)) * bfhi(z.w));
                *(u32x4*)(YG + ((size_t)half * 16384 + row) * DM + c8) = w; }
        }
        PH_END;
    }
    PH_IF GEMM_OUT(3, X, 12);
    PH_END;
    PH_IF LN_PHASE(16, 17, false);
#undef IN
#undef PH_IF
#undef PH_END
}

#ifndef N_LAUNCH_MODE
#define N_LAUNCH_MODE 1
#endif
extern "C" void kernel_launch(void* const* d_in, const int* in_sizes, int n_in, void* d_out, int out_size, void* d_ws, size_t ws_size, hipStream_t stream) {
    static int grid = 0;
    if (grid == 0) {
        if (n_in != 18 || in_sizes[0] != MTOK * DM || out_size != MTOK * DM || ws_size < WS_END) { fprintf(stderr, "kernel_launch: unexpected shapes / workspace (n_in %d, ws %zu)\n", n_in, ws_size); grid = -1; return; }
        int dev = 0, cus = 0, per_cu = 0;
        hipGetDevice(&dev); hipDeviceGetAttribute(&cus, hipDeviceAttributeMultiprocessorCount, dev);
        hipFuncSetAttribute((const void*)hybrid_fwd, hipFuncAttributeMaxDynamicSharedMemorySize, LDS_BYTES);
        hipOccupancyMaxActiveBlocksPerMultiprocessor(&per_cu, (const void*)hybrid_fwd, NWAVES * 64, LDS_BYTES);
        (void)hipGetLastError();
        if (per_cu < 1) per_cu = 1;
        grid = cus;
    }
    if (grid < 0) return;
    Args a{};
    for (int i = 0; i < 18; ++i) a.in[i] = (const float*)d_in[i];
    a.out = (float*)d_out; a.ws = (unsigned char*)d_ws;
    if (hipMemsetAsync((char*)d_ws + WS_BAR, 0, BAR_BYTES, stream) != hipSuccess) { fprintf(stderr, "kernel_launch: memset of the barrier words failed\n"); return; }
#if N_LAUNCH_MODE == 1
    a.ph_lo = 0; a.ph_hi = N_PHASES;
    void* params[] = {&a};
    hipError_t e = hipLaunchCooperativeKernel((const void*)hybrid_fwd, dim3(grid), dim3(NWAVES * 64), params, LDS_BYTES, stream);
    if (e != hipSuccess) fprintf(stderr, "cooperative launch failed: %s (grid %d)\n", hipGetErrorString(e), grid);
#else
    for (int p = 0; p < N_PHASES; ++p) { a.ph_lo = p; a.ph_hi = p + 1; hipLaunchKernelGGL(hybrid_fwd, dim3(grid), dim3(NWAVES * 64), LDS_BYTES, stream, a); }
#endif
}
```

Baseline: 3.284 ms.

## Unfold LayerNorm from GEMM epilogues into standalone LN phases; fold log2e into Q scale

Drops the LayerNorm folding, in which output-GEMM epilogues accumulated row statistics with atomics and input-GEMM epilogues applied mean/rstd corrections through precomputed column sums. Standalone LN phases now run between layers, and the weight transpose no longer computes folded column sums. Separately, log2(e) is folded into the Q scaling so attention masks skip the multiply, masking is skipped on fully visible tiles, and __syncthreads is replaced with an lgkmcnt-wait barrier. The unfolding adds three extra grid-wide phases and full passes over the activations, in exchange for simpler epilogues and no atomics.

```diff
diff --git a/kernel.hip b/kernel.hip
--- a/kernel.hip
+++ b/kernel.hip
@@ -10,7 +10,6 @@
 typedef short bf16x8 __attribute__((ext_vector_type(8)));
 typedef float f32x4 __attribute__((ext_vector_type(4)));
 typedef unsigned u32x4 __attribute__((ext_vector_type(4)));
-typedef unsigned u32x2 __attribute__((ext_vector_type(2)));
 constexpr int BM = 256, BK = 64, HALF = 128, HTB = HALF * BK * 2  , STAGE_BYTES = 8 * HTB, NXCD = 8, WGM = 8;
 
 __host__ __device__ __forceinline__ int lds_byte(int r, int c) { const int st = (r >> 4) * 2 + (c >> 5), rr = r & 15, cc = c & 31, ob = rr * 64 + cc * 2; return st * 1024 + (ob ^ (((ob >> 9) & 1) << 5)); }
@@ -37,7 +36,6 @@
 struct EpiIn {
     static constexpr bool PERM = true, AFTER_DRAIN = false;
     bf16_t* O; int ldc; int layer; const float* rope;
-    const float* stats; const float* cs; const float* cb; int row_off;
     __device__ __forceinline__ void operator()(const f32x4 (&acc)[2][2][4][2], const Unit& u, int wr, int wc, int fr, int fq) const {
         const int colt = u.pn * BM;
         int kind;
@@ -46,24 +44,21 @@
         else if (layer == 2) { kind = colt < 1024 ? 2 : (colt == 1024 ? 1 : (colt == 1280 ? 0 : 4)); }
         else { const int part = colt >> 10; const int t3 = part % 3; kind = part == 9 ? 4 : (t3 == 0 ? 2 : (t3 == 1 ? 1 : 0)); }
         const bool rope_on = (kind == 1 || kind == 2) && ((wc & 1) == 0);
-        const float sc = (kind == 2 || kind == 3) ? 0.125f : 1.0f;
+        const float sc = kind == 2 ? 0.125f * 1.4426950408889634f : (kind == 3 ? 0.125f : 1.0f);
         const int row0 = u.pm * BM + wr * 64 + fr, col0 = colt + wc * 32 + 8 * fq;
-        const bool fold = stats != nullptr;
-#pragma unroll
-        for (int bj = 0; bj < 2; ++bj) {
-            f32x4 cs0 = {0.f, 0.f, 0.f, 0.f}, cs1 = cs0, cb0 = cs0, cb1 = cs0;
-            if (fold) { const float* cp = cs + col0 + bj * HALF; const float* bp = cb + col0 + bj * HALF; cs0 = *(const f32x4*)cp; cs1 = *(const f32x4*)(cp + 4); cb0 = *(const f32x4*)bp; cb1 = *(const f32x4*)(bp + 4); }
-#pragma unroll
-            for (int ai = 0; ai < 2; ++ai)
-#pragma unroll
-                for (int m = 0; m < 4; ++m) {
-                    const int row = row0 + ai * HALF + m * 16;
+#pragma unroll
+        for (int ai = 0; ai < 2; ++ai)
+#pragma unroll
+            for (int m = 0; m < 4; ++m) {
+                const int row = row0 + ai * HALF + m * 16;
+                f32x4 c0 = {1.f, 1.f, 1.f, 1.f}, c1 = c0, s0 = {0.f, 0.f, 0.f, 0.f}, s1 = s0;
+                if (rope_on) { const float* rp = rope + (size_t)(row & 8191) * 16; c0 = *(const f32x4*)rp; c1 = *(const f32x4*)(rp + 4); s0 = *(const f32x4*)(rp + 8); s1 = *(const f32x4*)(rp + 12);
+                    if (fq == 0) { s0 = -s0; s1 = -s1; } if (fq >= 2) { c0 = (f32x4){1.f, 1.f, 1.f, 1.f}; c1 = c0; s0 = (f32x4){0.f, 0.f, 0.f, 0.f}; s1 = s0; } }
+                bf16_t* rowp = O + (size_t)row * ldc + col0;
+#pragma unroll
+                for (int bj = 0; bj < 2; ++bj) {
                     f32x4 v0 = acc[ai][bj][m][0], v1 = acc[ai][bj][m][1];
-                    if (fold) { const float s1 = stats[2 * (size_t)(row + row_off)], s2 = stats[2 * (size_t)(row + row_off) + 1]; const float mu = s1 * (1.f / 1024.f), var = s2 * (1.f / 1024.f) - mu * mu;
-                        const float rstd = 1.f / sqrtf(var + 1e-5f); v0 = (v0 - cs0 * mu) * rstd + cb0; v1 = (v1 - cs1 * mu) * rstd + cb1; }
                     if (rope_on) {
-                        const float* rp = rope + (size_t)(row & 8191) * 16; f32x4 c0 = *(const f32x4*)rp, c1 = *(const f32x4*)(rp + 4), s0 = *(const f32x4*)(rp + 8), s1 = *(const f32x4*)(rp + 12);
-                        if (fq == 0) { s0 = -s0; s1 = -s1; } if (fq >= 2) { c0 = (f32x4){1.f, 1.f, 1.f, 1.f}; c1 = c0; s0 = (f32x4){0.f, 0.f, 0.f, 0.f}; s1 = s0; }
                         f32x4 o0, o1;
 #pragma unroll
                         for (int e = 0; e < 4; ++e) { o0[e] = __shfl_xor(v0[e], 16); o1[e] = __shfl_xor(v1[e], 16); }
@@ -75,40 +70,25 @@
                         for (int e = 0; e < 4; ++e) { v0[e] = v0[e] * __builtin_amdgcn_rcpf(1.f + __builtin_amdgcn_exp2f(-1.4426950408889634f * v0[e])); v1[e] = v1[e] * __builtin_amdgcn_rcpf(1.f + __builtin_amdgcn_exp2f(-1.4426950408889634f * v1[e])); }
                     }
                     u32x4 w; w.x = cvt_pk_bf16(v0[0], v0[1]); w.y = cvt_pk_bf16(v0[2], v0[3]); w.z = cvt_pk_bf16(v1[0], v1[1]); w.w = cvt_pk_bf16(v1[2], v1[3]);
-                    *(u32x4*)(O + (size_t)row * ldc + col0 + bj * HALF) = w;
+                    *(u32x4*)(rowp + bj * HALF) = w;
                 }
-        }
+            }
     }
 };
 struct EpiOut {
     static constexpr bool PERM = false, AFTER_DRAIN = false;
-    const float* X; float* T; float alpha; const float* st_prev; const float* gp; const float* bp; float* st_out; bf16_t* XNo;
+    const float* X; float* T; float alpha;
     __device__ __forceinline__ void operator()(const f32x4 (&acc)[2][2][4][2], const Unit& u, int wr, int wc, int fr, int fq) const {
         const int row0 = u.pm * BM + wr * 64 + fr, col0 = u.pn * BM + wc * 32 + 4 * fq;
-        const bool prev = st_prev != nullptr;
-        f32x4 gv[2][2], bv[2][2];
-#pragma unroll
-        for (int bj = 0; bj < 2; ++bj)
-#pragma unroll
-            for (int n = 0; n < 2; ++n) { if (prev) { gv[bj][n] = *(const f32x4*)(gp + col0 + bj * HALF + 16 * n); bv[bj][n] = *(const f32x4*)(bp + col0 + bj * HALF + 16 * n); } else { gv[bj][n] = (f32x4){1.f, 1.f, 1.f, 1.f}; bv[bj][n] = (f32x4){0.f, 0.f, 0.f, 0.f}; } }
 #pragma unroll
         for (int ai = 0; ai < 2; ++ai)
 #pragma unroll
             for (int m = 0; m < 4; ++m) {
-                const int row = row0 + ai * HALF + m * 16; const size_t ro = (size_t)row * 1024 + col0;
-                float mu = 0.f, rstd = 1.f;
-                if (prev) { const float s1 = st_prev[2 * (size_t)row], s2 = st_prev[2 * (size_t)row + 1]; mu = s1 * (1.f / 1024.f); rstd = 1.f / sqrtf(s2 * (1.f / 1024.f) - mu * mu + 1e-5f); }
-                float a1 = 0.f, a2 = 0.f;
+                const size_t ro = (size_t)(row0 + ai * HALF + m * 16) * 1024 + col0;
 #pragma unroll
                 for (int bj = 0; bj < 2; ++bj)
 #pragma unroll
-                    for (int n = 0; n < 2; ++n) { const size_t o = ro + bj * HALF + 16 * n; f32x4 x = *(const f32x4*)(X + o);
-                        if (prev) x = (x - mu) * rstd * gv[bj][n] + bv[bj][n];
-                        const f32x4 t = x * alpha + acc[ai][bj][m][n]; *(f32x4*)(T + o) = t;
-                        if (st_out) { a1 += (t[0] + t[1]) + (t[2] + t[3]); a2 += (t[0] * t[0] + t[1] * t[1]) + (t[2] * t[2] + t[3] * t[3]);
-                            u32x2 w; w.x = cvt_pk_bf16(t[0], t[1]); w.y = cvt_pk_bf16(t[2], t[3]); *(u32x2*)(XNo + o) = w; } }
-                if (st_out) { a1 += __shfl_xor(a1, 16); a1 += __shfl_xor(a1, 32); a2 += __shfl_xor(a2, 16); a2 += __shfl_xor(a2, 32);
-                    if (fq == 0) { __hip_atomic_fetch_add(st_out + 2 * (size_t)row, a1, __ATOMIC_RELAXED, __HIP_MEMORY_SCOPE_AGENT); __hip_atomic_fetch_add(st_out + 2 * (size_t)row + 1, a2, __ATOMIC_RELAXED, __HIP_MEMORY_SCOPE_AGENT); } }
+                    for (int n = 0; n < 2; ++n) { const size_t o = ro + bj * HALF + 16 * n; const f32x4 x = *(const f32x4*)(X + o); *(f32x4*)(T + o) = x * alpha + acc[ai][bj][m][n]; }
             }
     }
 };
@@ -247,8 +227,7 @@
 constexpr size_t WS_WIN0 = 10 * MiB, WS_WIN1 = 18 * MiB, WS_WIN2 = 26 * MiB, WS_WIN3 = 31 * MiB, WS_WOUT = 51 * MiB;
 constexpr size_t WS_XN = 59 * MiB, WS_YG = 123 * MiB, WS_QKV = 187 * MiB, WS_END = 507 * MiB;
 constexpr int LDS_BYTES = 147456, RING_BYTES = 131072, MISC_OFF = RING_BYTES + 320;
-constexpr size_t WS_BAR = 9 * MiB, BAR_BYTES = 1 * MiB, WS_STATS = WS_BAR + 16 * 1024, WS_CS = WS_BAR + 784 * 1024, WS_CB = WS_CS + 120 * 1024;
-constexpr int CSLD = 10240;
+constexpr size_t WS_BAR = 9 * MiB, BAR_BYTES = 16384;
 
 __device__ __forceinline__ unsigned f2bf(float f) { unsigned u = __builtin_bit_cast(unsigned, f); return (u + 0x7fffu + ((u >> 16) & 1u)) >> 16; }
 __device__ __forceinline__ unsigned pk2(float lo, float hi) { return pg8::cvt_pk_bf16(lo, hi); }
@@ -263,17 +242,11 @@
 __device__ __forceinline__ float fexp2(float x) { return __builtin_amdgcn_exp2f(x); }
 __device__ __forceinline__ float flog2(float x) { return __builtin_amdgcn_logf(x); }
 
-template <bool FOLD>
-__device__ __forceinline__ void transpose_item(const float* W, int K, int N, bf16_t* WT, LAS float* scr, int item, int lane, const float* gp, const float* bp, float* cs, float* cb) {
+__device__ __forceinline__ void transpose_item(const float* W, int K, int N, bf16_t* WT, LAS float* scr, int item, int lane) {
     const int nblk = N / 32, kb = item / nblk, nb = item % nblk, k0 = 64 * kb, n0 = 32 * nb;
     float wv[32];
 #pragma unroll
     for (int i = 0; i < 32; ++i) wv[i] = W[(size_t)(k0 + 2 * i + (lane >> 5)) * N + n0 + (lane & 31)];
-    if (FOLD) { float cbp = 0.f;
-#pragma unroll
-        for (int i = 0; i < 32; ++i) { const int k = k0 + 2 * i + (lane >> 5); cbp += bp[k] * wv[i]; wv[i] *= gp[k]; }
-        cbp += __shfl_xor(cbp, 32);
-        if (lane < 32) __hip_atomic_fetch_add(cb + n0 + lane, cbp, __ATOMIC_RELAXED, __HIP_MEMORY_SCOPE_AGENT); }
 #pragma unroll
     for (int i = 0; i < 32; ++i) scr[(2 * i + (lane >> 5)) * 33 + (lane & 31)] = wv[i];
     asm volatile("s_waitcnt lgkmcnt(0)" ::: "memory");
@@ -281,10 +254,7 @@
 #pragma unroll
     for (int j = 0; j < 4; ++j) { const int n = (lane >> 3) + 8 * j; const LAS float* s = scr + (8 * c) * 33 + n;
         u32x4 o; o.x = pk2(s[0 * 33], s[1 * 33]); o.y = pk2(s[2 * 33], s[3 * 33]); o.z = pk2(s[4 * 33], s[5 * 33]); o.w = pk2(s[6 * 33], s[7 * 33]);
-        *(u32x4*)(WT + (size_t)(n0 + n) * K + k0 + 8 * c) = o;
-        if (FOLD) { float a = (bflo(o.x) + bfhi(o.x)) + (bflo(o.y) + bfhi(o.y)) + (bflo(o.z) + bfhi(o.z)) + (bflo(o.w) + bfhi(o.w));
-            a += __shfl_xor(a, 1); a += __shfl_xor(a, 2); a += __shfl_xor(a, 4);
-            if (c == 0) __hip_atomic_fetch_add(cs + n0 + n, a, __ATOMIC_RELAXED, __HIP_MEMORY_SCOPE_AGENT); } }
+        *(u32x4*)(WT + (size_t)(n0 + n) * K + k0 + 8 * c) = o; }
     asm volatile("s_waitcnt lgkmcnt(0)" ::: "memory");
 }
 
@@ -406,60 +376,7 @@
     for (int nq = 0; nq < NQ; ++nq) { const size_t row = (size_t)(rb + t0 + 16 * nq + ql); store_gated(o[nq], 1.f, Zh + row * ld, YG + row * DM + h * 64, g); }
 }
 
-template <int MODE>
-__device__ __forceinline__ void band_unit(const bf16_t* Qh, const bf16_t* Kh, const bf16_t* Vh, int ld, int rowbase, int dil, int L, int i0, int max_back, float sink2, bool has_sink,
-                                          const bf16_t* Zh, bf16_t* Yh, int yld, size_t yrow_off, float* lse, int h, LAS char* vst, int lane) {
-    const int g = lane >> 4, ql = lane & 15;
-    bf16x8 qf[NQ][2]; f32x4 o[NQ][4]; float m[NQ], l[NQ];
-#pragma unroll
-    for (int nq = 0; nq < NQ; ++nq) { const bf16_t* qp = Qh + (size_t)(rowbase + (i0 + 16 * nq + ql) * dil) * ld + 8 * g; qf[nq][0] = ldg8(qp); qf[nq][1] = ldg8(qp + 32);
-        m[nq] = has_sink ? sink2 : -1e30f; l[nq] = (has_sink && g == 0) ? 1.f : 0.f;
-#pragma unroll
-        for (int dt = 0; dt < 4; ++dt) o[nq][dt] = (f32x4){0.f, 0.f, 0.f, 0.f}; }
-    int kstart = i0 - 128; if (kstart < 0) kstart = 0;
-    bf16x8 kfn[2][2]; u32x4 vrn[4];
-#define BAND_PREFETCH(kb_) do { const int kb__ = (kb_); int vt[4]; \
-        _Pragma("unroll") for (int i = 0; i < 4; ++i) { int kk = kb__ + (lane >> 3) + 8 * i; kk = kk > L - 1 ? L - 1 : kk; vt[i] = rowbase + kk * dil; } \
-        int k0 = kb__ + ql, k1 = kb__ + 16 + ql; k0 = k0 > L - 1 ? L - 1 : k0; k1 = k1 > L - 1 ? L - 1 : k1; \
-        load_kfrag(kfn, Kh, ld, rowbase + k0 * dil, rowbase + k1 * dil, g); load_vraw(vrn, Vh, ld, vt, lane); } while (0)
-    BAND_PREFETCH(kstart);
-    for (int kb = kstart; kb < i0 + QW; kb += 32) {
-        bf16x8 kf[2][2]; bf16x8 vf[4];
-#pragma unroll
-        for (int a = 0; a < 2; ++a)
-#pragma unroll
-            for (int c = 0; c < 2; ++c) kf[a][c] = kfn[a][c];
-        stage_v(vst, vrn, lane);
-        if (kb + 32 < i0 + QW) BAND_PREFETCH(kb + 32);
-        read_vfrag(vf, vst, lane);
-#pragma unroll
-        for (int nq = 0; nq < NQ; ++nq) {
-            const int qlo = i0 + 16 * nq;
-            if (kb > qlo + 15 || kb + 31 < qlo - max_back) continue;
-            const int qi = qlo + ql;
-            f32x4 s[2]; qk_tiles(s[0], s[1], kf, qf[nq]);
-#pragma unroll
-            for (int T = 0; T < 2; ++T)
-#pragma unroll
-                for (int e = 0; e < 4; ++e) { const int dist = qi - (kb + 16 * T + 4 * g + e); s[T][e] = (dist >= 0 && dist <= max_back) ? s[T][e] * LOG2E : -__builtin_inff(); }
-            softmax_pv(s[0], s[1], m[nq], l[nq], o[nq], vf);
-        }
-    }
-#undef BAND_PREFETCH
-#pragma unroll
-    for (int nq = 0; nq < NQ; ++nq) {
-        float lt = l[nq]; lt += __shfl_xor(lt, 16); lt += __shfl_xor(lt, 32);
-        const float inv = 1.f / lt; const int tok = rowbase + (i0 + 16 * nq + ql) * dil;
-        if (MODE == 0) store_gated(o[nq], inv, Zh + (size_t)tok * ld, Yh + ((size_t)tok + yrow_off) * yld, g);
-        else {
-            bf16_t* op = Yh + (size_t)tok * yld;
-#pragma unroll
-            for (int dt = 0; dt < 4; ++dt) { u32x2 w; w.x = pk2(o[nq][dt][0] * inv, o[nq][dt][1] * inv); w.y = pk2(o[nq][dt][2] * inv, o[nq][dt][3] * inv); *(u32x2*)(op + 16 * dt + 4 * g) = w; }
-            if (g == 0) lse[(size_t)tok * 16 + h] = (m[nq] + flog2(lt)) * LN2F;
-        }
-    }
-}
-
+#define LDS_BARRIER() asm volatile("s_waitcnt lgkmcnt(0)\n\ts_barrier" ::: "memory")
 constexpr int BL_KIMG = 0, BL_VIMG = 384 * VROW;
 template <int MODE>
 __device__ __forceinline__ void band_lds_phase(bf16_t* QKV, bf16_t* YG, float* LSE, const float* sinks, LAS unsigned char* lds, int G, int tid) {
@@ -484,11 +401,11 @@
     if (U < NUNITS) BL_LOAD(U);
     for (; U < NUNITS; U += G) {
         BL_DECODE(U)
-        __syncthreads();
+        LDS_BARRIER();
         { LAS char* kw = Kimg + (tid >> 3) * VROW + (tid & 7) * 16; LAS char* vw = Vimg + (tid >> 3) * VROW + (tid & 7) * 16;
 #pragma unroll
           for (int c = 0; c < 6; ++c) { if (64 * c < d_nrows) { *(LAS u32x4*)(kw + c * 64 * VROW) = pre[c]; *(LAS u32x4*)(vw + c * 64 * VROW) = pre[6 + c]; } } }
-        __syncthreads();
+        LDS_BARRIER();
         bf16x8 qf[2][2];
 #pragma unroll
         for (int nq = 0; nq < 2; ++nq) { qf[nq][0] = qn[nq][0]; qf[nq][1] = qn[nq][1]; }
@@ -518,10 +435,12 @@
                 if (kb > qlo + 15 || kb + 31 < qlo - max_back) continue;
                 const int qi = qlo + ql;
                 f32x4 s[2]; qk_tiles(s[0], s[1], kf, qf[nq]);
-#pragma unroll
-                for (int T = 0; T < 2; ++T)
-#pragma unroll
-                    for (int e = 0; e < 4; ++e) { const int dist = qi - (kb + 16 * T + 4 * g + e); s[T][e] = (dist >= 0 && dist <= max_back) ? s[T][e] * LOG2E : -__builtin_inff(); }
+                if (!(kb + 31 <= qlo && qlo + 15 - kb <= max_back)) {
+#pragma unroll
+                    for (int T = 0; T < 2; ++T)
+#pragma unroll
+                        for (int e = 0; e < 4; ++e) { const int dist = qi - (kb + 16 * T + 4 * g + e); s[T][e] = (dist >= 0 && dist <= max_back) ? s[T][e] : -__builtin_inff(); }
+                }
                 softmax_pv(s[0], s[1], m[nq], l[nq], o[nq], vf);
             }
         }
@@ -605,10 +524,12 @@
             if (kb > t0 + 16 * nq + 15) continue;
             const int t = t0 + 16 * nq + ql;
             f32x4 s[2]; qk_tiles(s[0], s[1], kf, qf[nq]);
-#pragma unroll
-            for (int T = 0; T < 2; ++T)
-#pragma unroll
-                for (int e = 0; e < 4; ++e) { const int key = kb + 16 * T + 4 * g + e; s[T][e] = (key <= t) ? s[T][e] * LOG2E : -__builtin_inff(); }
+            if (kb + 31 > t0 + 16 * nq) {
+#pragma unroll
+                for (int T = 0; T < 2; ++T)
+#pragma unroll
+                    for (int e = 0; e < 4; ++e) { const int key = kb + 16 * T + 4 * g + e; s[T][e] = (key <= t) ? s[T][e] : -__builtin_inff(); }
+            }
             softmax_pv(s[0], s[1], m[nq], l[nq], o[nq], vf);
         }
     }
@@ -627,13 +548,13 @@
     constexpr int ld = 4096;
     const int lane = tid & 63, wave = __builtin_amdgcn_readfirstlane(tid >> 6), g = lane >> 4, ql = lane & 15;
     LAS char* Kimg = (LAS char*)lds + MR_KIMG; LAS char* Vimg = (LAS char*)lds + MR_VIMG; LAS unsigned* list = (LAS unsigned*)(lds + MR_LIST); LAS unsigned* cnt = (LAS unsigned*)(lds + MR_CNT);
-    __syncthreads();
+    LDS_BARRIER();
     if (tid == 0) *cnt = 0u;
     const int rb = b * SEQ + j * 256;
 #pragma unroll
     for (int i = 0; i < 4; ++i) { const int chunk = tid + 512 * i, row = chunk >> 3, c = chunk & 7; const bf16_t* src = QKV + (size_t)(rb + row) * ld + h * 64 + 8 * c;
         *(LAS u32x4*)(Kimg + row * VROW + c * 16) = *(const u32x4*)(src + 1024); *(LAS u32x4*)(Vimg + row * VROW + c * 16) = *(const u32x4*)(src + 2048); }
-    __syncthreads();
+    LDS_BARRIER();
     const unsigned* selp = SEL + (size_t)(b * 16 + h) * SEQ;
     {
         unsigned mks[16];
@@ -647,7 +568,7 @@
             base = (unsigned)__builtin_amdgcn_readfirstlane((int)base);
             if (hit) { const unsigned rank = __builtin_popcount(mk & ((1u << j) - 1u)); const unsigned pos = base + (unsigned)__popcll(bal & ((1ull << lane) - 1ull)); list[pos] = (unsigned)(tb + lane) | (rank << 16); } }
     }
-    __syncthreads();
+    LDS_BARRIER();
     const int n = (int)*cnt, ntiles = (n + 15) >> 4;
     unsigned e_n = 0u; bool valid_n = false; bf16x8 q0n = {0, 0, 0, 0, 0, 0, 0, 0}, q1n = q0n; u32x2 ovn[4]; float oldn = 0.f;
 #pragma unroll
@@ -667,7 +588,7 @@
         f32x4 s[16]; float mx = -1e30f;
 #pragma unroll
         for (int T = 0; T < 16; ++T) { const LAS char* kp = Kimg + (16 * T + ql) * VROW + 16 * g; const bf16x8 a0 = *(const LAS bf16x8*)kp, a1 = *(const LAS bf16x8*)(kp + 64);
-            f32x4 a = {0.f, 0.f, 0.f, 0.f}; a = MFMA16(a0, q0, a); a = MFMA16(a1, q1, a); s[T] = a * LOG2E; mx = fmaxf(mx, fmaxf(fmaxf(s[T][0], s[T][1]), fmaxf(s[T][2], s[T][3]))); }
+            f32x4 a = {0.f, 0.f, 0.f, 0.f}; a = MFMA16(a0, q0, a); a = MFMA16(a1, q1, a); s[T] = a; mx = fmaxf(mx, fmaxf(fmaxf(s[T][0], s[T][1]), fmaxf(s[T][2], s[T][3]))); }
         mx = fmaxf(mx, __shfl_xor(mx, 16)); mx = fmaxf(mx, __shfl_xor(mx, 32));
         float l = 0.f; f32x4 o[4];
 #pragma unroll
@@ -806,10 +727,7 @@
             const int N = mi < 4 ? n_in[mi] : 1024; const int items = 16 * (N / 32);
             const float* W = mi < 4 ? args.in[w_in_idx[mi]] : args.in[w_out_idx[mi - 4]];
             bf16_t* WT = mi < 4 ? WIN[mi] : WOUT + (size_t)(mi - 4) * 1024 * 1024;
-            if (mi >= 1 && mi <= 3) { const int gi[4] = {0, 3, 7, 12}; const float* gp = args.in[gi[mi]]; const float* bp = args.in[gi[mi] + 1];
-                float* cs = (float*)(ws + WS_CS) + (mi - 1) * CSLD; float* cb = (float*)(ws + WS_CB) + (mi - 1) * CSLD;
-                for (int it = gw; it < items; it += NGW) transpose_item<true>(W, 1024, N, WT, scr, it, lane, gp, bp, cs, cb); }
-            else for (int it = gw; it < items; it += NGW) transpose_item<false>(W, 1024, N, WT, scr, it, lane, nullptr, nullptr, nullptr, nullptr);
+            for (int it = gw; it < items; it += NGW) transpose_item(W, 1024, N, WT, scr, it, lane);
         }
         const int gt = blockIdx.x * (NWAVES * 64) + tid, NGT = G * NWAVES * 64;
         for (int idx = gt; idx < SEQ * 8; idx += NGT) { const int pos = idx >> 3, i = idx & 7;
@@ -825,13 +743,10 @@
     }
     PH_END;
 
-#define GEMM_IN(layer_, A_, Mrows_, N_, rowoff_) do { pg8::Gemm gg{(A_), WIN[layer_], (Mrows_), (N_), DM}; pg8::StaticOrder S; S.init((Mrows_), (N_), G, (int)blockIdx.x); \
-        pg8::EpiIn E{QKV, (N_), (layer_), rope, (layer_) == 0 ? nullptr : (const float*)(ws + WS_STATS) + (size_t)((layer_) - 1) * MTOK * 2, (const float*)(ws + WS_CS) + ((layer_) - 1) * CSLD, (const float*)(ws + WS_CB) + ((layer_) - 1) * CSLD, (rowoff_)}; \
-        pg8::gemm_phase<pg8::EpiIn, pg8::StaticOrder, true, true>(ldsl, gg, S, E); } while (0)
-#define GEMM_OUT(layer_, Xsrc_, gidx_) do { pg8::Gemm gg{YG, WOUT + (size_t)(layer_) * 1024 * 1024, MTOK, DM, DM}; pg8::StaticOrder S; S.init(MTOK, DM, G, (int)blockIdx.x); \
-        pg8::EpiOut E{(Xsrc_), X, DN_ALPHA, (layer_) == 0 ? nullptr : (const float*)(ws + WS_STATS) + (size_t)((layer_) - 1) * MTOK * 2, args.in[gidx_], args.in[(gidx_) + 1], \
-                      (layer_) == 3 ? nullptr : (float*)(ws + WS_STATS) + (size_t)(layer_) * MTOK * 2, XN}; \
-        pg8::gemm_phase<pg8::EpiOut, pg8::StaticOrder, true, true>(ldsl, gg, S, E); } while (0)
+#define GEMM_IN(layer_, A_, Mrows_, N_) do { pg8::Gemm gg{(A_), WIN[layer_], (Mrows_), (N_), DM}; pg8::StaticOrder S; S.init((Mrows_), (N_), G, (int)blockIdx.x); \
+        pg8::EpiIn E{QKV, (N_), (layer_), rope}; pg8::gemm_phase<pg8::EpiIn, pg8::StaticOrder, true, true>(ldsl, gg, S, E); } while (0)
+#define GEMM_OUT(layer_, Xsrc_) do { pg8::Gemm gg{YG, WOUT + (size_t)(layer_) * 1024 * 1024, MTOK, DM, DM}; pg8::StaticOrder S; S.init(MTOK, DM, G, (int)blockIdx.x); \
+        pg8::EpiOut E{(Xsrc_), X, DN_ALPHA}; pg8::gemm_phase<pg8::EpiOut, pg8::StaticOrder, true, true>(ldsl, gg, S, E); } while (0)
 #define LN_PHASE(gidx_, bidx_, write_xn_) do { const float* gp = args.in[gidx_]; const float* bp = args.in[bidx_]; \
         f32x4 gv[4], bv[4]; _Pragma("unroll") for (int jj = 0; jj < 4; ++jj) { gv[jj] = *(const f32x4*)(gp + 4 * lane + 256 * jj); bv[jj] = *(const f32x4*)(bp + 4 * lane + 256 * jj); } \
         for (int r = gw; r < MTOK; r += NGW) { float* xr = X + (size_t)r * DM + 4 * lane; f32x4 v[4]; float s = 0.f; \
@@ -842,13 +757,15 @@
             _Pragma("unroll") for (int jj = 0; jj < 4; ++jj) { v[jj] = v[jj] * rstd * gv[jj] + bv[jj]; *(f32x4*)(xr + 256 * jj) = v[jj]; \
                 if (write_xn_) { u32x2 w; w.x = pk2(v[jj][0], v[jj][1]); w.y = pk2(v[jj][2], v[jj][3]); *(u32x2*)(XN + (size_t)r * DM + 4 * lane + 256 * jj) = w; } } } } while (0)
 
-    PH_IF GEMM_IN(0, XN, MTOK, 4096, 0);
+    PH_IF GEMM_IN(0, XN, MTOK, 4096);
     PH_END;
     PH_IF { for (int u = gw; u < NBATCH * 16 * (SEQ / QW); u += NGW) { const int bh = u & 63, q64 = u >> 6; sb_unit(QKV, YG, bh >> 4, bh & 15, q64 * QW, vst, lane); } }
     PH_END;
-    PH_IF GEMM_OUT(0, args.in[0], 3);
-    PH_END;
-    PH_IF GEMM_IN(1, XN, MTOK, 4096, 0);
+    PH_IF GEMM_OUT(0, args.in[0]);
+    PH_END;
+    PH_IF LN_PHASE(3, 4, true);
+    PH_END;
+    PH_IF GEMM_IN(1, XN, MTOK, 4096);
     PH_END;
     PH_IF {
         for (int u = gw; u < NBATCH * 16 * 32; u += NGW) { const int j = u & 31, bh = u >> 5, b = bh >> 4, h = bh & 15;
@@ -897,19 +814,23 @@
             *(u32x4*)(YG + off) = w; }
     }
     PH_END;
-    PH_IF GEMM_OUT(1, X, 3);
-    PH_END;
-    PH_IF GEMM_IN(2, XN, MTOK, 2560, 0);
+    PH_IF GEMM_OUT(1, X);
+    PH_END;
+    PH_IF LN_PHASE(7, 8, true);
+    PH_END;
+    PH_IF GEMM_IN(2, XN, MTOK, 2560);
     PH_END;
     PH_IF {
         band_lds_phase<0>(QKV, YG, nullptr, args.in[10], ldsl, G, tid);
     }
     PH_END;
-    PH_IF GEMM_OUT(2, X, 7);
+    PH_IF GEMM_OUT(2, X);
+    PH_END;
+    PH_IF LN_PHASE(12, 13, true);
     PH_END;
 #pragma unroll 1
     for (int half = 0; half < 2; ++half) {
-        PH_IF GEMM_IN(3, XN + (size_t)half * 16384 * DM, 16384, 10240, half * 16384);
+        PH_IF GEMM_IN(3, XN + (size_t)half * 16384 * DM, 16384, 10240);
         PH_END;
         PH_IF {
             band_lds_phase<1>(QKV, YG, LSE0, nullptr, ldsl, G, tid);
@@ -932,7 +853,7 @@
         }
         PH_END;
     }
-    PH_IF GEMM_OUT(3, X, 12);
+    PH_IF GEMM_OUT(3, X);
     PH_END;
     PH_IF LN_PHASE(16, 17, false);
 #undef IN
```

Measured after the change: 3.270 ms. No clear change (-0.4%).
